# Kernel tuning notes

Hardware: AMD Instinct MI355X
Metric: run time of the kernel (lower is better)

## Reference

```python
"""Hybrid decoder trunk: 4 layers of parallel head groups (HGRN2 gated linear recurrence | native sparse attention).

Inputs:  x (BATCH, SEQ, D_MODEL) float32 residual stream; p (DEPTH, BATCH, SEQ, 256) per-layer input embeddings; learned params.
Output:  (BATCH, SEQ, D_MODEL) float32.
Per layer: h += W_out [ HGRN2 group * silu(z_hg) | NSA group * silu(z_nsa) ]; h += sigmoid(W_pg rmsnorm(h)) * (W_pp p[i]).
"""
import jax, jax.numpy as jnp
from jax import lax
import numpy as np

D_MODEL = 1024
BATCH = 4
SEQ = 4096
DEPTH = 4

D_MIX = D_MODEL
HG_HEADS = 4
HG_DK = 128
HG_DV = 128
HG_W = HG_HEADS * HG_DV
HG_CHUNK = 64
NSA_HEADS = 8
NSA_KV_HEADS = 2
NSA_DH = 64
NSA_G = NSA_HEADS // NSA_KV_HEADS
NSA_W = NSA_HEADS * NSA_DH
KV_W = NSA_KV_HEADS * NSA_DH
CMP_BLOCK = 32
CMP_STRIDE = 16
CMP_HIDDEN = 128
SLC_BLOCK = 64
SLC_TOPK = 16
SLC_Q_BLOCK = 64
WINDOW = 512
Q_BLOCK = 128
FORCE_SCORE = 1e4
ROPE_THETA = 500000.0
ROPE_DIM = NSA_DH // 4
PLE_DIM = 256
RMS_EPS = 1e-6
IN_SPLITS = (HG_W,) * 5 + (NSA_W,) + (KV_W,) * 6 + (3 * NSA_HEADS, NSA_W)
IN_COLS = 5 * HG_W + NSA_W + 6 * KV_W + 3 * NSA_HEADS + NSA_W


def rmsnorm(x, g):
    xf = x.astype(jnp.float32)
    var = jnp.mean(xf * xf, axis=-1, keepdims=True)
    return (xf * lax.rsqrt(var + RMS_EPS)).astype(x.dtype) * g


def masked_softmax(s, mask):
    s = jnp.where(mask, s.astype(jnp.float32), -jnp.inf)
    m = jnp.max(s, axis=-1, keepdims=True)
    m = jnp.where(jnp.isfinite(m), m, 0.0)
    e = jnp.where(mask, jnp.exp(s - m), 0.0)
    return e / jnp.maximum(jnp.sum(e, axis=-1, keepdims=True), 1e-30)


def rope_tables(seq):
    pos = jnp.arange(seq, dtype=jnp.float32)
    inv = ROPE_THETA ** (-jnp.arange(0, ROPE_DIM, 2, dtype=jnp.float32) / ROPE_DIM)
    ang = pos[:, None] * inv[None, :]
    return jnp.cos(ang), jnp.sin(ang)


def partial_rope(x, cos, sin):
    half = ROPE_DIM // 2
    x1, x2, xp = x[..., :half], x[..., half:ROPE_DIM], x[..., ROPE_DIM:]
    c = cos.astype(x.dtype)
    s = sin.astype(x.dtype)
    return jnp.concatenate([x1 * c - x2 * s, x1 * s + x2 * c, xp], axis=-1)


def heads(a, n):
    B, T, W = a.shape
    return a.reshape(B, T, n, W // n).transpose(0, 2, 1, 3)


def hgrn2_chunkwise(q, log_f, k, v):
    """S_t = diag(f_t) S_{t-1} + k_t v_t^T (k = 1 - f), o_t = S_t^T q_t. q,log_f,k [B,H,T,DK], v [B,H,T,DV]."""
    B, H, T, DK = q.shape
    DV = v.shape[-1]
    C = HG_CHUNK
    N = T // C

    def to_chunks(a):
        return jnp.moveaxis(a.reshape(B, H, N, C, a.shape[-1]), 2, 0)

    causal = jnp.tril(jnp.ones((C, C), dtype=bool))[:, :, None]

    def step(S, inp):
        qi, lfi, ki, vi = inp
        b = jnp.cumsum(lfi.astype(jnp.float32), axis=-2)
        diff = b[..., :, None, :] - b[..., None, :, :]
        decay = jnp.exp(jnp.where(causal, diff, -jnp.inf))
        A = jnp.einsum('bhtd,bhsd,bhtsd->bhts', qi, ki, decay)
        o = jnp.einsum('bhts,bhsv->bhtv', A, vi) + jnp.einsum('bhtd,bhdv->bhtv', qi * jnp.exp(b), S)
        b_last = b[..., -1:, :]
        S_new = jnp.exp(b_last[..., 0, :])[..., None] * S + jnp.einsum(
            'bhsd,bhsv->bhdv', ki * jnp.exp(b_last - b), vi)
        return S_new, o

    S0 = jnp.zeros((B, H, DK, DV), jnp.float32)
    _, o = lax.scan(step, S0, (to_chunks(q), to_chunks(log_f), to_chunks(k), to_chunks(v)))
    return jnp.moveaxis(o, 0, 2).reshape(B, H, T, DV).astype(v.dtype)


def compress(kv, pe, w1, w2):
    """Overlapping blocks (length CMP_BLOCK, stride CMP_STRIDE) -> one token via MLP with intra-block pos. emb."""
    B, G, T, dh = kv.shape
    NC = (T - CMP_BLOCK) // CMP_STRIDE + 1
    idx = jnp.arange(NC)[:, None] * CMP_STRIDE + jnp.arange(CMP_BLOCK)[None, :]
    blocks = kv[:, :, idx, :] + pe
    flat = blocks.reshape(B, G, NC, CMP_BLOCK * dh)
    return jax.nn.silu(flat @ w1) @ w2


def window_attn(q, k, v, scale):
    """Sliding-window causal attention over banded key blocks. q [B,KVH,G,T,dh], k,v [B,KVH,T,dh]."""
    B, KVH, G, T, dh = q.shape
    NB = T // Q_BLOCK
    NW = WINDOW // Q_BLOCK
    pad = ((0, 0), (0, 0), (WINDOW, 0), (0, 0))
    kb = jnp.pad(k, pad).reshape(B, KVH, NB + NW, Q_BLOCK, dh)
    vb = jnp.pad(v, pad).reshape(B, KVH, NB + NW, Q_BLOCK, dh)
    band_k = jnp.concatenate([kb[:, :, i:i + NB] for i in range(NW + 1)], axis=3)
    band_v = jnp.concatenate([vb[:, :, i:i + NB] for i in range(NW + 1)], axis=3)
    qb = q.reshape(B, KVH, G, NB, Q_BLOCK, dh)
    s = jnp.einsum('bgnxqd,bgxkd->bgnxqk', qb, band_k) * scale
    qpos = jnp.arange(NB)[:, None] * Q_BLOCK + jnp.arange(Q_BLOCK)[None, :]
    kpos = jnp.arange(NB)[:, None] * Q_BLOCK - WINDOW + jnp.arange((NW + 1) * Q_BLOCK)[None, :]
    d = qpos[:, :, None] - kpos[:, None, :]
    mask = (d >= 0) & (d < WINDOW) & (kpos[:, None, :] >= 0)
    p = masked_softmax(s, mask)
    o = jnp.einsum('bgnxqk,bgxkd->bgnxqd', p.astype(v.dtype), band_v)
    return o.reshape(B, KVH, G, T, dh)


def selected_attn(q, k, v, sel, scale):
    """Attention over GATHERED top-k selection blocks. q [B,KVH,G,T,dh], k,v [B,KVH,T,dh], sel [B,KVH,T,K]."""
    B, KVH, G, T, dh = q.shape
    K = sel.shape[-1]
    NB = T // SLC_Q_BLOCK
    qb = jnp.moveaxis(q.reshape(B, KVH, G, NB, SLC_Q_BLOCK, dh), 3, 0)
    sb = jnp.moveaxis(sel.reshape(B, KVH, NB, SLC_Q_BLOCK, K), 2, 0)
    t0 = jnp.arange(NB) * SLC_Q_BLOCK
    bi = jnp.arange(B)[:, None, None, None]
    gi = jnp.arange(KVH)[None, :, None, None]

    def one(args):
        qx, sx, s0 = args
        tok = (sx[..., None] * SLC_BLOCK + jnp.arange(SLC_BLOCK)).reshape(B, KVH, SLC_Q_BLOCK, K * SLC_BLOCK)
        kg = k[bi, gi, tok]
        vg = v[bi, gi, tok]
        s = jnp.einsum('bgnqd,bgqkd->bgnqk', qx, kg) * scale
        qpos = s0 + jnp.arange(SLC_Q_BLOCK)
        mask = (tok <= qpos[:, None])[:, :, None]
        p = masked_softmax(s, mask)
        return jnp.einsum('bgnqk,bgqkd->bgnqd', p.astype(vg.dtype), vg)

    o = lax.map(one, (qb, sb, t0))
    return jnp.moveaxis(o, 0, 3).reshape(B, KVH, G, T, dh)


def setup_inputs(seed: int = 0) -> dict:
    key = jax.random.key(seed)
    ks = jax.random.split(key, 16)
    n = jax.random.normal
    f32 = jnp.float32
    return {
        "x": n(ks[0], (BATCH, SEQ, D_MODEL), f32),
        "p": n(ks[1], (DEPTH, BATCH, SEQ, PLE_DIM), f32),
        "norm_g": 1.0 + 0.05 * n(ks[2], (DEPTH, D_MODEL), f32),
        "w_in": n(ks[3], (DEPTH, D_MODEL, IN_COLS), f32) * D_MODEL ** -0.5,
        "hgrn_lb": 0.5 * n(ks[4], (DEPTH, HG_HEADS * HG_DK), f32),
        "hgrn_onorm_g": 1.0 + 0.05 * n(ks[5], (DEPTH, HG_DV), f32),
        "nsa_qnorm_g": 1.0 + 0.05 * n(ks[6], (DEPTH, NSA_DH), f32),
        "nsa_knorm_g": 1.0 + 0.05 * n(ks[7], (DEPTH, 3, NSA_DH), f32),
        "cmp_pe": 0.1 * n(ks[8], (DEPTH, 2, CMP_BLOCK, NSA_DH), f32),
        "cmp_w1": n(ks[9], (DEPTH, 2, CMP_BLOCK * NSA_DH, CMP_HIDDEN), f32) * (CMP_BLOCK * NSA_DH) ** -0.5,
        "cmp_w2": n(ks[10], (DEPTH, 2, CMP_HIDDEN, NSA_DH), f32) * CMP_HIDDEN ** -0.5,
        "w_out": n(ks[11], (DEPTH, D_MIX, D_MODEL), f32) * (0.5 * D_MIX ** -0.5),
        "ple_norm_g": 1.0 + 0.05 * n(ks[12], (DEPTH, D_MODEL), f32),
        "w_pg": n(ks[13], (DEPTH, D_MODEL, D_MODEL), f32) * D_MODEL ** -0.5,
        "w_pp": n(ks[14], (DEPTH, PLE_DIM, D_MODEL), f32) * (0.5 * PLE_DIM ** -0.5),
    }


def reference(x, p, norm_g, w_in, hgrn_lb, hgrn_onorm_g, nsa_qnorm_g, nsa_knorm_g,
              cmp_pe, cmp_w1, cmp_w2, w_out, ple_norm_g, w_pg, w_pp):
    B, T, _ = x.shape
    KVH, G, dh = NSA_KV_HEADS, NSA_G, NSA_DH
    scale = dh ** -0.5
    split_points = np.cumsum(IN_SPLITS)[:-1].tolist()

    cos, sin = rope_tables(T)
    lb_all = jnp.cumsum(jax.nn.softmax(hgrn_lb.astype(jnp.float32), axis=0), axis=0)
    lb_all = lb_all - lb_all[0]

    NC = (T - CMP_BLOCK) // CMP_STRIDE + 1
    NSB = T // SLC_BLOCK
    top_k = min(SLC_TOPK, NSB)
    c_tok = jnp.arange(NC)[:, None] * CMP_STRIDE + jnp.arange(CMP_BLOCK)[None, :]
    overlap = jnp.mean((c_tok[..., None] // SLC_BLOCK == jnp.arange(NSB)).astype(jnp.float32), axis=1)
    c_end = jnp.arange(NC) * CMP_STRIDE + CMP_BLOCK - 1
    cmp_mask = c_end[None, :] <= jnp.arange(T)[:, None]
    cur = (jnp.arange(T) // SLC_BLOCK)[:, None]
    jb = jnp.arange(NSB)[None, :]
    forced = (jb == 0) | (jb == cur) | (jb == cur - 1)
    eligible = jb <= cur

    h = x
    for i in range(DEPTH):
        xn = rmsnorm(h, norm_g[i])
        proj = xn @ w_in[i]
        (hq, hf, hi, hgo, hz, nq, kcm, vcm, ksl, vsl, kwn, vwn, ngate, nz) = jnp.split(proj, split_points, axis=-1)

        lb = lb_all[i].reshape(HG_HEADS, 1, HG_DK)
        fl = heads(hf, HG_HEADS).astype(jnp.float32)
        log_f = jnp.logaddexp(jnp.log(lb), jnp.log1p(-lb) + jax.nn.log_sigmoid(fl))
        k_hg = (1.0 - lb) * jax.nn.sigmoid(-fl)
        o_hg = hgrn2_chunkwise(heads(hq, HG_HEADS), log_f, k_hg, heads(hi, HG_HEADS))
        o_hg = rmsnorm(o_hg, hgrn_onorm_g[i]).transpose(0, 2, 1, 3).reshape(B, T, HG_W)
        y_hg = o_hg * jax.nn.sigmoid(hgo) * jax.nn.silu(hz)

        qn = rmsnorm(heads(nq, NSA_HEADS), nsa_qnorm_g[i])
        q_nope = qn.reshape(B, KVH, G, T, dh)
        q_rope = partial_rope(qn, cos, sin).reshape(B, KVH, G, T, dh)

        kc = rmsnorm(compress(heads(kcm, KVH), cmp_pe[i, 0], cmp_w1[i, 0], cmp_w2[i, 0]), nsa_knorm_g[i, 0])
        vc = compress(heads(vcm, KVH), cmp_pe[i, 1], cmp_w1[i, 1], cmp_w2[i, 1])
        s_cmp = jnp.einsum('bgntd,bgcd->bgntc', q_nope, kc) * scale
        p_cmp = masked_softmax(s_cmp, cmp_mask)
        o_cmp = jnp.einsum('bgntc,bgcd->bgntd', p_cmp.astype(vc.dtype), vc)

        imp = jnp.einsum('bgntc,cj->bgtj', p_cmp, overlap)
        score = jnp.where(forced, FORCE_SCORE, jnp.where(eligible, imp, -1.0))
        _, sel = lax.top_k(score, top_k)
        k_sl = partial_rope(rmsnorm(heads(ksl, KVH), nsa_knorm_g[i, 1]), cos, sin)
        o_slc = selected_attn(q_rope, k_sl, heads(vsl, KVH), sel, scale)

        k_wn = partial_rope(rmsnorm(heads(kwn, KVH), nsa_knorm_g[i, 2]), cos, sin)
        o_win = window_attn(q_rope, k_wn, heads(vwn, KVH), scale)

        gates = jax.nn.sigmoid(ngate).reshape(B, T, 3, KVH, G).transpose(2, 0, 3, 4, 1)[..., None]
        o_nsa = gates[0] * o_cmp + gates[1] * o_slc + gates[2] * o_win
        o_nsa = o_nsa.reshape(B, NSA_HEADS, T, dh).transpose(0, 2, 1, 3).reshape(B, T, NSA_W)
        y_nsa = o_nsa * jax.nn.silu(nz)

        h = h + jnp.concatenate([y_hg, y_nsa], axis=-1) @ w_out[i]

        gate = jax.nn.sigmoid(rmsnorm(h, ple_norm_g[i]) @ w_pg[i])
        h = h + gate * (p[i] @ w_pp[i])
    return h
```

## Files before the change

### kernel.hip

```cpp
#include <hip/hip_runtime.h>
#include <stdint.h>
#include <cstdio>

constexpr int D_MODEL = 1024, BATCH = 4, SEQ = 4096, DEPTH = 4, MROWS = BATCH * SEQ;
constexpr int HG_HEADS = 4, HG_DK = 128, HG_DV = 128, HG_W = 512;
constexpr int NSA_HEADS = 8, KVH = 2, DH = 64, GRP = 4, NSA_W = 512, KV_W = 128;
constexpr int CMP_BLOCK = 32, CMP_STRIDE = 16, CMP_HIDDEN = 128, SLC_BLOCK = 64, SLC_TOPK = 16, WINDOW = 512;
constexpr int NC = (SEQ - CMP_BLOCK) / CMP_STRIDE + 1;
constexpr int NSB = SEQ / SLC_BLOCK;
constexpr int PLE = 256;
constexpr int IN_COLS = 4376;
constexpr int NPROJ = 4608;
constexpr int PP = 4480;
constexpr float RMS_EPS = 1e-6f;
constexpr int C_HQ = 0, C_HF = 512, C_HI = 1024, C_HGO = 1536, C_HZ = 2048, C_NQ = 2560, C_KCM = 3072, C_VCM = 3200,
              C_KSL = 3328, C_VSL = 3456, C_KWN = 3584, C_VWN = 3712, C_NGATE = 3840, C_NZ = 3968;
constexpr int SRC_NGATE_END = 3864;

typedef unsigned short bf16;
#define LAS __attribute__((address_space(3)))
__device__ __forceinline__ float bf2f(bf16 v) { return __uint_as_float((unsigned)v << 16); }
__device__ __forceinline__ unsigned f2bf(float f) { unsigned u = __float_as_uint(f); return (u + 0x7fffu + ((u >> 16) & 1u)) >> 16; }
__device__ __forceinline__ unsigned pk2(float lo, float hi) { return f2bf(lo) | (f2bf(hi) << 16); }
__device__ __forceinline__ float sigmoidf_(float x) { return 1.f / (1.f + expf(-x)); }
__device__ __forceinline__ float siluf_(float x) { return x * sigmoidf_(x); }
__device__ __forceinline__ float fast_sigmoid(float x) { return __builtin_amdgcn_rcpf(1.f + __builtin_amdgcn_exp2f(-1.4426950408889634f * x)); }

namespace pg8 {
#define PG8_LAS __attribute__((address_space(3)))
typedef unsigned short bf16_t;
typedef short bf16x8 __attribute__((ext_vector_type(8)));
typedef float f32x4 __attribute__((ext_vector_type(4)));
typedef unsigned u32x4 __attribute__((ext_vector_type(4)));
constexpr int BM = 256, BK = 64, HALF = 128, HTB = HALF * BK * 2  , STAGE_BYTES = 8 * HTB, NXCD = 8, WGM = 8;

__host__ __device__ __forceinline__ int lds_byte(int r, int c) { const int st = (r >> 4) * 2 + (c >> 5), rr = r & 15, cc = c & 31, ob = rr * 64 + cc * 2; return st * 1024 + (ob ^ (((ob >> 9) & 1) << 5)); }
__host__ __device__ __forceinline__ void stage_rc(int b, int& R, int& C) { const int st = b / 1024, sb = b % 1024, swz = sb ^ (((sb >> 9) & 1) << 5); R = (st >> 1) * 16 + swz / 64; C = (st & 1) * 32 + (swz % 64) / 2; }
__host__ __device__ __forceinline__ int perm32(int rho) { const int n = rho >> 4, i = rho & 15; return 8 * (i >> 2) + 4 * n + (i & 3); }

struct Unit { int pm, pn; };
struct Gemm { const bf16_t* A; const bf16_t* Bt; int M, N, K; };

struct StaticOrder {
    int nM, nN, nwg, G, c;
    __host__ __device__ void init(int M, int N, int G_, int c_) { nM = M / BM; nN = N / BM; nwg = nM * nN; G = G_; c = c_; }
    __host__ __device__ bool next(int i, Unit& u) const {
        const long L = (long)i * G + c; if (L >= nwg) return false;
        int wgid = (int)L; { const int q = nwg / NXCD, r = nwg % NXCD, xcd = wgid % NXCD, off = wgid / NXCD; wgid = (xcd < r ? xcd * (q + 1) : r * (q + 1) + (xcd - r) * q) + off; }
        const int nig = WGM * nN, gid = wgid / nig, fm = gid * WGM, gsz = (nM - fm) < WGM ? (nM - fm) : WGM;
        u.pm = fm + ((wgid % nig) % gsz); u.pn = (wgid % nig) / gsz; return true;
    }
    __device__ __forceinline__ void a_ready(const Unit&) const {}
    __device__ __forceinline__ void done(const Unit&) const {}
};

__device__ __forceinline__ unsigned cvt_pk_bf16(float lo, float hi) { unsigned r; asm volatile("v_cvt_pk_bf16_f32 %0, %1, %2" : "=v"(r) : "v"(lo), "v"(hi)); return r; }
template <class Epi, class Sched, bool ALIGN_EPI = false, bool SP2 = false>
__device__ __forceinline__ void gemm_phase(PG8_LAS unsigned char* lds, const Gemm g, const Sched& S, const Epi& E) {
    const int tid = threadIdx.x, wid = __builtin_amdgcn_readfirstlane(tid >> 6), lane = tid & 63, wr = wid >> 2, wc = wid & 3, fr = lane & 15, fq = lane >> 4;
    const int K = g.K, nt = K / BK;
    unsigned voffA[2], voffB[2];
#pragma unroll
    for (int i = 0; i < 2; ++i) { int R, C; stage_rc(tid * 16 + i * 8192, R, C); const int Rb = Epi::PERM ? ((R & ~31) + perm32(R & 31)) : R;
        voffA[i] = (unsigned)(R * K + C) * 2u; voffB[i] = (unsigned)(Rb * K + C) * 2u; }
    const size_t kstep = (size_t)(BK * 2);
    const size_t hstep = (size_t)HALF * K * 2;
    const size_t tstep = 2 * hstep;
    const unsigned ldsw = (unsigned)wid * 1024u;
    const int aoff = lds_byte(wr * 64 + fr, fq * 8), boff = lds_byte(wc * 32 + fr, fq * 8);
#define PG8_SA(b, h) (((b) * 2 + (h)) * HTB)
#define PG8_SB(b, h) ((4 + (b) * 2 + (h)) * HTB)
#define PG8_STAGE(bufoff, gbase, voff) do { _Pragma("unroll") for (int _i = 0; _i < 2; ++_i) \
        __builtin_amdgcn_global_load_lds((const unsigned*)((const char*)(gbase) + (voff)[_i]), (PG8_LAS unsigned*)(lds + (bufoff) + ldsw + _i * 8192), 16, 0, 0); } while (0)
#define PG8_LDA(dst, b, h) do { _Pragma("unroll") for (int m = 0; m < 4; ++m) _Pragma("unroll") for (int k = 0; k < 2; ++k) dst[m][k] = *(const PG8_LAS bf16x8*)(lds + PG8_SA(b, h) + aoff + m * 2048 + k * 1024); } while (0)
#define PG8_LDB(dst, b, h) do { _Pragma("unroll") for (int n = 0; n < 2; ++n) _Pragma("unroll") for (int k = 0; k < 2; ++k) dst[n][k] = *(const PG8_LAS bf16x8*)(lds + PG8_SB(b, h) + boff + n * 2048 + k * 1024); } while (0)
#define PG8_MMA(ai, bj, At, Bt) do { __builtin_amdgcn_s_setprio(1); _Pragma("unroll") for (int m = 0; m < 4; ++m) _Pragma("unroll") for (int n = 0; n < 2; ++n) _Pragma("unroll") for (int k = 0; k < 2; ++k) \
        acc[ai][bj][m][n] = __builtin_amdgcn_mfma_f32_16x16x32_bf16(Bt[n][k], At[m][k], acc[ai][bj][m][n], 0, 0, 0); __builtin_amdgcn_s_setprio(0); } while (0)
#define PG8_WAIT_V(n) asm volatile("s_waitcnt vmcnt(" #n ")" ::: "memory")
#define PG8_WAIT_L(n) asm volatile("s_waitcnt lgkmcnt(" #n ")" ::: "memory")
#define PG8_BAR __builtin_amdgcn_s_barrier()
#define PG8_SCHED __builtin_amdgcn_sched_barrier(0)
    Unit cur, nxt; int ui = 0;
    if (!S.next(0, cur)) return;
    f32x4 acc[2][2][4][2];
#pragma unroll
    for (int a = 0; a < 2; ++a)
#pragma unroll
        for (int b = 0; b < 2; ++b)
#pragma unroll
            for (int m = 0; m < 4; ++m)
#pragma unroll
                for (int n = 0; n < 2; ++n) acc[a][b][m][n] = (f32x4){0.f, 0.f, 0.f, 0.f};
    bf16x8 At[4][2], B0[2][2], B1[2][2];
    const char* cA = (const char*)g.A + (size_t)cur.pm * tstep; const char* cB = (const char*)g.Bt + (size_t)cur.pn * tstep;
    S.a_ready(cur);
    if constexpr (SP2) {
        PG8_STAGE(PG8_SB(0, 0), cB, voffB); PG8_STAGE(PG8_SB(0, 1), cB + hstep, voffB); PG8_STAGE(PG8_SA(0, 0), cA, voffA); PG8_STAGE(PG8_SA(0, 1), cA + hstep, voffA);
        if (wr == 1) PG8_BAR;
        PG8_WAIT_V(2); PG8_BAR;
        PG8_STAGE(PG8_SB(1, 0), cB + kstep, voffB); PG8_STAGE(PG8_SA(1, 0), cA + kstep, voffA); PG8_STAGE(PG8_SB(1, 1), cB + hstep + kstep, voffB);
        PG8_WAIT_V(6); PG8_BAR;
    } else {
        PG8_STAGE(PG8_SB(0, 0), cB, voffB); PG8_STAGE(PG8_SA(0, 0), cA, voffA); PG8_STAGE(PG8_SB(0, 1), cB + hstep, voffB); PG8_STAGE(PG8_SA(0, 1), cA + hstep, voffA);
        if (wr == 1) PG8_BAR;
        PG8_WAIT_V(4); PG8_BAR;
        PG8_STAGE(PG8_SB(1, 0), cB + kstep, voffB); PG8_STAGE(PG8_SA(1, 0), cA + kstep, voffA); PG8_STAGE(PG8_SB(1, 1), cB + hstep + kstep, voffB);
        PG8_WAIT_V(6); PG8_BAR;
    }
    for (;;) {
        const bool has_next = S.next(ui + 1, nxt);
        const char* nA = has_next ? (const char*)g.A + (size_t)nxt.pm * tstep : cA; const char* nB = has_next ? (const char*)g.Bt + (size_t)nxt.pn * tstep : cB;
        for (int t = 0; t < nt; t += 2) {
            const bool last = (t == nt - 2);
            const char* a1 = cA + (size_t)(t + 1) * kstep;
            const char* a2 = last ? nA : cA + (size_t)(t + 2) * kstep; const char* b2 = last ? nB : cB + (size_t)(t + 2) * kstep;
            const char* a3 = a2 + kstep; const char* b3 = b2 + kstep;
            if (last && has_next) S.a_ready(nxt);
            if constexpr (SP2) {
            PG8_LDB(B0, 0, 0); PG8_LDB(B1, 0, 1); PG8_SCHED; PG8_LDA(At, 0, 0); PG8_STAGE(PG8_SA(1, 1), a1 + hstep, voffA);
            PG8_WAIT_V(8); PG8_WAIT_L(0); PG8_BAR; PG8_MMA(0, 0, At, B0); PG8_MMA(0, 1, At, B1); PG8_BAR; PG8_SCHED;
            PG8_LDA(At, 0, 1); PG8_STAGE(PG8_SB(0, 0), b2, voffB); PG8_STAGE(PG8_SB(0, 1), b2 + hstep, voffB); PG8_STAGE(PG8_SA(0, 0), a2, voffA);
            PG8_WAIT_V(8); PG8_WAIT_L(0); PG8_BAR; PG8_MMA(1, 0, At, B0); PG8_MMA(1, 1, At, B1); PG8_BAR; PG8_SCHED;
            PG8_LDB(B0, 1, 0); PG8_LDB(B1, 1, 1); PG8_SCHED; PG8_LDA(At, 1, 0); PG8_STAGE(PG8_SA(0, 1), a2 + hstep, voffA);
            PG8_WAIT_V(8); PG8_WAIT_L(0); PG8_BAR; PG8_MMA(0, 0, At, B0); PG8_MMA(0, 1, At, B1); PG8_BAR; PG8_SCHED;
            PG8_LDA(At, 1, 1); PG8_STAGE(PG8_SB(1, 0), b3, voffB); PG8_STAGE(PG8_SB(1, 1), b3 + hstep, voffB); PG8_STAGE(PG8_SA(1, 0), a3, voffA);
            PG8_WAIT_V(8); PG8_WAIT_L(0); PG8_BAR; PG8_MMA(1, 0, At, B0); PG8_MMA(1, 1, At, B1); PG8_BAR; PG8_SCHED;
            } else {
            PG8_LDB(B0, 0, 0); PG8_SCHED; PG8_LDA(At, 0, 0); PG8_STAGE(PG8_SA(1, 1), a1 + hstep, voffA);
            PG8_WAIT_L(8); PG8_BAR; PG8_WAIT_L(0); PG8_MMA(0, 0, At, B0); PG8_BAR; PG8_SCHED;
            PG8_LDB(B1, 0, 1); PG8_STAGE(PG8_SB(0, 0), b2, voffB);
            PG8_BAR; PG8_WAIT_L(0); PG8_MMA(0, 1, At, B1); PG8_BAR;
            PG8_LDA(At, 0, 1); PG8_STAGE(PG8_SA(0, 0), a2, voffA);
            PG8_BAR; PG8_WAIT_L(0); PG8_MMA(1, 0, At, B0); PG8_BAR; PG8_SCHED;
            PG8_STAGE(PG8_SB(0, 1), b2 + hstep, voffB);
            PG8_WAIT_V(6); PG8_BAR; PG8_MMA(1, 1, At, B1); PG8_BAR;
            PG8_LDB(B0, 1, 0); PG8_SCHED; PG8_LDA(At, 1, 0); PG8_STAGE(PG8_SA(0, 1), a2 + hstep, voffA);
            PG8_WAIT_L(8); PG8_BAR; PG8_WAIT_L(0); PG8_MMA(0, 0, At, B0); PG8_BAR; PG8_SCHED;
            PG8_LDB(B1, 1, 1); PG8_STAGE(PG8_SB(1, 0), b3, voffB);
            PG8_BAR; PG8_WAIT_L(0); PG8_MMA(0, 1, At, B1); PG8_BAR;
            PG8_LDA(At, 1, 1); PG8_STAGE(PG8_SA(1, 0), a3, voffA);
            PG8_BAR; PG8_WAIT_L(0); PG8_MMA(1, 0, At, B0); PG8_BAR; PG8_SCHED;
            PG8_STAGE(PG8_SB(1, 1), b3 + hstep, voffB);
            PG8_WAIT_V(6); PG8_BAR; PG8_MMA(1, 1, At, B1); PG8_BAR;
            }
        }
        if constexpr (ALIGN_EPI) { if (wr == 0) PG8_BAR; }
        if constexpr (!Epi::AFTER_DRAIN) { E(acc, cur, wr, wc, fr, fq); S.done(cur); }
        if (!has_next) break;
#pragma unroll
        for (int a = 0; a < 2; ++a)
#pragma unroll
            for (int b = 0; b < 2; ++b)
#pragma unroll
                for (int m = 0; m < 4; ++m)
#pragma unroll
                    for (int n = 0; n < 2; ++n) acc[a][b][m][n] = (f32x4){0.f, 0.f, 0.f, 0.f};
        cur = nxt; cA = nA; cB = nB; ++ui;
        if constexpr (ALIGN_EPI) { if (wr == 1) PG8_BAR; }
    }
    PG8_WAIT_V(0);
    if constexpr (!ALIGN_EPI) { if (wr == 0) PG8_BAR; }
    PG8_BAR;
    if constexpr (Epi::AFTER_DRAIN) { E.fused(acc, cur, wr, wc, fr, fq, lds, wid, lane); S.done(cur); }
#undef PG8_SA
#undef PG8_SB
#undef PG8_STAGE
#undef PG8_LDA
#undef PG8_LDB
#undef PG8_MMA
#undef PG8_WAIT_V
#undef PG8_WAIT_L
#undef PG8_BAR
#undef PG8_SCHED
}
}

namespace pg8 {
typedef unsigned u32x2 __attribute__((ext_vector_type(2)));
__device__ __forceinline__ float row_rstd(const float* rs, int row) {
    const f32x4* p = (const f32x4*)(rs + (size_t)row * 16);
    const f32x4 a = p[0], b = p[1], c = p[2], d = p[3];
    const float s = ((a[0] + a[1]) + (a[2] + a[3])) + ((b[0] + b[1]) + (b[2] + b[3])) + ((c[0] + c[1]) + (c[2] + c[3])) + ((d[0] + d[1]) + (d[2] + d[3]));
    return rsqrtf(s * (1.0f / 1024.0f) + 1e-6f);
}
struct EpiProj {
    static constexpr bool PERM = true, AFTER_DRAIN = false;
    bf16_t* O; int ldc; const float* rs; int ncols_store;
    __device__ __forceinline__ void operator()(const f32x4 (&acc)[2][2][4][2], const Unit& u, int wr, int wc, int fr, int fq) const {
        const int row0 = u.pm * BM + wr * 64 + fr, col0 = u.pn * BM + wc * 32 + 8 * fq;
#pragma unroll
        for (int ai = 0; ai < 2; ++ai)
#pragma unroll
            for (int m = 0; m < 4; ++m) {
                const int row = row0 + ai * HALF + m * 16;
                const float sc = rs ? row_rstd(rs, row) : 1.0f;
                bf16_t* rowp = O + (size_t)row * ldc + col0;
#pragma unroll
                for (int bj = 0; bj < 2; ++bj) {
                    if (col0 + bj * HALF < ncols_store) {
                        const f32x4 v0 = acc[ai][bj][m][0] * sc, v1 = acc[ai][bj][m][1] * sc;
                        u32x4 w; w.x = cvt_pk_bf16(v0[0], v0[1]); w.y = cvt_pk_bf16(v0[2], v0[3]); w.z = cvt_pk_bf16(v1[0], v1[1]); w.w = cvt_pk_bf16(v1[2], v1[3]);
                        *(u32x4*)(rowp + bj * HALF) = w;
                    }
                }
            }
    }
};
struct EpiHnew {
    static constexpr bool PERM = false, AFTER_DRAIN = false;
    float* H; bf16_t* HN; float* RS;
    __device__ __forceinline__ void operator()(const f32x4 (&acc)[2][2][4][2], const Unit& u, int wr, int wc, int fr, int fq) const {
        const int row0 = u.pm * BM + wr * 64 + fr, col0 = u.pn * BM + wc * 32 + 4 * fq;
#pragma unroll
        for (int ai = 0; ai < 2; ++ai)
#pragma unroll
            for (int m = 0; m < 4; ++m) {
                const int row = row0 + ai * HALF + m * 16;
                const size_t off = (size_t)row * 1024 + col0;
                float ss = 0.f;
#pragma unroll
                for (int bj = 0; bj < 2; ++bj)
#pragma unroll
                    for (int n = 0; n < 2; ++n) {
                        const f32x4 h4 = *(const f32x4*)(H + off + bj * HALF + n * 16);
                        const f32x4 v = h4 + acc[ai][bj][m][n];
                        *(f32x4*)(H + off + bj * HALF + n * 16) = v;
                        u32x2 w; w.x = cvt_pk_bf16(v[0], v[1]); w.y = cvt_pk_bf16(v[2], v[3]);
                        *(u32x2*)(HN + off + bj * HALF + n * 16) = w;
                        ss += (v[0] * v[0] + v[1] * v[1]) + (v[2] * v[2] + v[3] * v[3]);
                    }
                ss += __shfl_xor(ss, 16); ss += __shfl_xor(ss, 32);
                if (fq == 0) RS[(size_t)row * 16 + u.pn * 4 + wc] = ss;
            }
    }
};
struct EpiPle {
    static constexpr bool PERM = false, AFTER_DRAIN = false;
    float* H; bf16_t* HB; const float* RSi; float* RSo; const bf16_t* PPb;
    __device__ __forceinline__ void operator()(const f32x4 (&acc)[2][2][4][2], const Unit& u, int wr, int wc, int fr, int fq) const {
        const int row0 = u.pm * BM + wr * 64 + fr, col0 = u.pn * BM + wc * 32 + 4 * fq;
#pragma unroll
        for (int ai = 0; ai < 2; ++ai)
#pragma unroll
            for (int m = 0; m < 4; ++m) {
                const int row = row0 + ai * HALF + m * 16;
                const size_t off = (size_t)row * 1024 + col0;
                const float sc = row_rstd(RSi, row);
                float ss = 0.f;
#pragma unroll
                for (int bj = 0; bj < 2; ++bj)
#pragma unroll
                    for (int n = 0; n < 2; ++n) {
                        const f32x4 h4 = *(const f32x4*)(H + off + bj * HALF + n * 16);
                        const u32x2 pw = *(const u32x2*)(PPb + off + bj * HALF + n * 16);
                        const f32x4 a = acc[ai][bj][m][n] * sc;
                        f32x4 v;
                        v[0] = h4[0] + fast_sigmoid(a[0]) * __uint_as_float(pw.x << 16);
                        v[1] = h4[1] + fast_sigmoid(a[1]) * __uint_as_float(pw.x & 0xffff0000u);
                        v[2] = h4[2] + fast_sigmoid(a[2]) * __uint_as_float(pw.y << 16);
                        v[3] = h4[3] + fast_sigmoid(a[3]) * __uint_as_float(pw.y & 0xffff0000u);
                        *(f32x4*)(H + off + bj * HALF + n * 16) = v;
                        if (HB) { u32x2 w; w.x = cvt_pk_bf16(v[0], v[1]); w.y = cvt_pk_bf16(v[2], v[3]); *(u32x2*)(HB + off + bj * HALF + n * 16) = w; }
                        ss += (v[0] * v[0] + v[1] * v[1]) + (v[2] * v[2] + v[3] * v[3]);
                    }
                if (RSo) {
                    ss += __shfl_xor(ss, 16); ss += __shfl_xor(ss, 32);
                    if (fq == 0) RSo[(size_t)row * 16 + u.pn * 4 + wc] = ss;
                }
            }
    }
};
}

constexpr int GEMM_LDS = 147456;
struct GemmArgs { const bf16* A; const bf16* Bt; int M, N, K, mode; bf16* O16; float* H; const float* RSi; float* RSo; const bf16* PPb; };

__global__ void __launch_bounds__(512, 2) k_gemm_phase(GemmArgs a) {
    extern __shared__ __attribute__((aligned(16))) unsigned char lds[];
    pg8::Gemm g{a.A, a.Bt, a.M, a.N, a.K};
    pg8::StaticOrder S; S.init(a.M, a.N, gridDim.x, blockIdx.x);
    LAS unsigned char* l = (LAS unsigned char*)lds;
    if (a.mode == 0) { pg8::EpiProj E{a.O16, PP, a.RSi, PP}; pg8::gemm_phase<pg8::EpiProj, pg8::StaticOrder, true, true>(l, g, S, E); }
    else if (a.mode == 1) { pg8::EpiProj E{a.O16, 1024, nullptr, 1024}; pg8::gemm_phase<pg8::EpiProj, pg8::StaticOrder, true, true>(l, g, S, E); }
    else if (a.mode == 2) { pg8::EpiHnew E{a.H, a.O16, a.RSo}; pg8::gemm_phase<pg8::EpiHnew, pg8::StaticOrder, true, true>(l, g, S, E); }
    else { pg8::EpiPle E{a.H, a.O16, a.RSi, a.RSo, a.PPb}; pg8::gemm_phase<pg8::EpiPle, pg8::StaticOrder, true, true>(l, g, S, E); }
}

__device__ __forceinline__ int map_col(int n, int remap) { return (remap && n >= SRC_NGATE_END) ? n + 104 : n; }
__global__ void __launch_bounds__(256) k_transpose_w(const float* __restrict__ W, int K, int N, bf16* __restrict__ WT, const float* __restrict__ gk, int remap) {
    __shared__ float scr_all[4][64 * 33];
    const int lane = threadIdx.x & 63, wave = threadIdx.x >> 6;
    float* scr = scr_all[wave];
    const int nblk = (N + 31) / 32, nitems = (K / 64) * nblk;
    for (int item = blockIdx.x * 4 + wave; item < nitems; item += gridDim.x * 4) {
        const int kb = item / nblk, nb = item % nblk, k0 = 64 * kb, n0 = 32 * nb;
        for (int i = 0; i < 32; ++i) {
            const int kk = 2 * i + (lane >> 5), n = n0 + (lane & 31);
            float v = (n < N) ? W[(size_t)(k0 + kk) * N + n] : 0.f;
            if (gk) v *= gk[k0 + kk];
            scr[kk * 33 + (lane & 31)] = v;
        }
        asm volatile("s_waitcnt lgkmcnt(0)" ::: "memory");
        const int c = lane & 7;
        for (int j = 0; j < 4; ++j) {
            const int nl = (lane >> 3) + 8 * j, n = n0 + nl;
            if (n < N) {
                const float* s = scr + (8 * c) * 33 + nl;
                uint4 o; o.x = pk2(s[0 * 33], s[1 * 33]); o.y = pk2(s[2 * 33], s[3 * 33]); o.z = pk2(s[4 * 33], s[5 * 33]); o.w = pk2(s[6 * 33], s[7 * 33]);
                *(uint4*)(WT + (size_t)map_col(n, remap) * K + k0 + 8 * c) = o;
            }
        }
        asm volatile("s_waitcnt lgkmcnt(0)" ::: "memory");
    }
}
__global__ void __launch_bounds__(256) k_prep_x(const float* __restrict__ x, float* __restrict__ h, bf16* __restrict__ HB, float* __restrict__ RS) {
    const int lane = threadIdx.x & 63, row = blockIdx.x * 4 + (threadIdx.x >> 6);
    const float4* xr = (const float4*)(x + (size_t)row * D_MODEL) + lane;
    float4* hr = (float4*)(h + (size_t)row * D_MODEL) + lane;
    uint2* br = (uint2*)(HB + (size_t)row * D_MODEL) + lane;
    float ss = 0.f;
#pragma unroll
    for (int j = 0; j < 4; ++j) {
        const float4 v = xr[64 * j];
        hr[64 * j] = v;
        uint2 w; w.x = pk2(v.x, v.y); w.y = pk2(v.z, v.w); br[64 * j] = w;
        ss += (v.x * v.x + v.y * v.y) + (v.z * v.z + v.w * v.w);
    }
    for (int o = 32; o > 0; o >>= 1) ss += __shfl_xor(ss, o);
    if (lane < 16) RS[(size_t)row * 16 + lane] = (lane == 0) ? ss : 0.f;
}
__global__ void k_f32_to_bf16(const float* __restrict__ src, bf16* __restrict__ dst, int n4) {
    int i = blockIdx.x * blockDim.x + threadIdx.x;
    if (i >= n4) return;
    const float4 v = ((const float4*)src)[i];
    uint2 w; w.x = pk2(v.x, v.y); w.y = pk2(v.z, v.w);
    ((uint2*)dst)[i] = w;
}
__global__ void k_tables(const float* __restrict__ hgrn_lb, float* __restrict__ lb_all, float* __restrict__ ropec, float* __restrict__ ropes) {
    int i = blockIdx.x * blockDim.x + threadIdx.x;
    if (i < HG_W) {
        float v0 = hgrn_lb[i], v1 = hgrn_lb[HG_W + i], v2 = hgrn_lb[2 * HG_W + i], v3 = hgrn_lb[3 * HG_W + i];
        float m = fmaxf(fmaxf(v0, v1), fmaxf(v2, v3));
        v0 = expf(v0 - m); v1 = expf(v1 - m); v2 = expf(v2 - m); v3 = expf(v3 - m);
        float s = v0 + v1 + v2 + v3;
        lb_all[i] = 0.f; lb_all[HG_W + i] = v1 / s; lb_all[2 * HG_W + i] = v1 / s + v2 / s; lb_all[3 * HG_W + i] = v1 / s + v2 / s + v3 / s;
    }
    if (i < SEQ * 8) {
        int t = i >> 3, j = i & 7;
        double inv = pow(500000.0, -(double)(2 * j) / 16.0);
        double ang = (double)t * inv;
        ropec[i] = (float)cos(ang);
        ropes[i] = (float)sin(ang);
    }
}
namespace att {
using bf16x8 = __attribute__((ext_vector_type(8))) short;
using s16x4 = __attribute__((ext_vector_type(4))) short;
using f32x16 = __attribute__((ext_vector_type(16))) float;
using u32x4 = __attribute__((ext_vector_type(4))) unsigned;
constexpr int NW = 8, QBLK = 32, KVBLK = 64;
__device__ __forceinline__ int crow(int r, int hi) { return (r & 3) + 8 * (r >> 2) + 4 * hi; }
#define SBAR() __builtin_amdgcn_sched_barrier(0)
constexpr int NSLOT = 3, SLOTB = 8192;
constexpr int LDS_K = 0, LDS_V = NSLOT * SLOTB, LDS_WS = 2 * NSLOT * SLOTB, LDS_OST = LDS_WS + NW * 64 * 4, LDS_IMP = LDS_OST + NW * 4096, LDS_BYTES = LDS_IMP + 65536;
constexpr float C2 = 0.125f * 1.4426950408889634f;
__device__ __forceinline__ void glds16(const void* gsrc, unsigned lds_dst) { unsigned keep;
  asm volatile("s_mov_b32 %0, m0\n\ts_mov_b32 m0, %2\n\ts_nop 0\n\tglobal_load_lds_dwordx4 %1, off\n\ts_mov_b32 m0, %0" : "=&s"(keep) : "v"(gsrc), "s"(lds_dst) : "memory"); }
__device__ __forceinline__ float max3f(float a, float b, float c) { float r; asm("v_max3_f32 %0, %1, %2, %3" : "=v"(r) : "v"(a), "v"(b), "v"(c)); return r; }
__device__ __forceinline__ float max2f(float a, float b) { float r; asm("v_max_f32_e32 %0, %1, %2" : "=v"(r) : "v"(a), "v"(b)); return r; }
__device__ __forceinline__ float fadd_s(float a, float b) { float r; asm("v_add_f32_e32 %0, %1, %2" : "=v"(r) : "v"(a), "v"(b)); return r; }
__device__ __forceinline__ float fsub_s(float a, float b) { float r; asm("v_sub_f32_e32 %0, %1, %2" : "=v"(r) : "v"(a), "v"(b)); return r; }
typedef float f32x2_t __attribute__((ext_vector_type(2))); typedef __bf16 bf16x2_t __attribute__((ext_vector_type(2)));
__device__ __forceinline__ unsigned cvtpk_s(float lo, float hi) { f32x2_t v = {lo, hi}; bf16x2_t b = __builtin_convertvector(v, bf16x2_t); return __builtin_bit_cast(unsigned, b); }
#define WAIT_BAR(N) asm volatile("s_waitcnt vmcnt(" #N ") lgkmcnt(0)\n\ts_barrier" ::: "memory")

__device__ __forceinline__ void qkt(f32x16& p0, f32x16& p1, const char* Kslot, const bf16x8* qr, const f32x16& negm, int r32, int hi) {
  const char* kb = Kslot + hi * 1024 + r32 * 16;
#pragma unroll
  for (int d0 = 0; d0 < 4; ++d0) {
    const bf16x8 b0 = *reinterpret_cast<const bf16x8*>(kb + d0 * 2048);
    const bf16x8 b1 = *reinterpret_cast<const bf16x8*>(kb + d0 * 2048 + 512);
    if (d0 == 0) { p0 = __builtin_amdgcn_mfma_f32_32x32x16_bf16(b0, qr[0], negm, 0, 0, 0); p1 = __builtin_amdgcn_mfma_f32_32x32x16_bf16(b1, qr[0], negm, 0, 0, 0); }
    else { p0 = __builtin_amdgcn_mfma_f32_32x32x16_bf16(b0, qr[d0], p0, 0, 0, 0); p1 = __builtin_amdgcn_mfma_f32_32x32x16_bf16(b1, qr[d0], p1, 0, 0, 0); } }
}
typedef __attribute__((address_space(3))) const char* lds_cptr;
typedef short v4i16_t __attribute__((ext_vector_type(4)));
__device__ __forceinline__ void kload8(bf16x8* kf, lds_cptr kp) {
  kf[0] = *(const __attribute__((address_space(3))) bf16x8*)(kp);        kf[1] = *(const __attribute__((address_space(3))) bf16x8*)(kp + 512);
  kf[2] = *(const __attribute__((address_space(3))) bf16x8*)(kp + 2048); kf[3] = *(const __attribute__((address_space(3))) bf16x8*)(kp + 2560);
  kf[4] = *(const __attribute__((address_space(3))) bf16x8*)(kp + 4096); kf[5] = *(const __attribute__((address_space(3))) bf16x8*)(kp + 4608);
  kf[6] = *(const __attribute__((address_space(3))) bf16x8*)(kp + 6144); kf[7] = *(const __attribute__((address_space(3))) bf16x8*)(kp + 6656);
}
__device__ __forceinline__ void kload2(bf16x8* kf, lds_cptr kp, int j) { kf[2 * j] = *(const __attribute__((address_space(3))) bf16x8*)(kp + j * 2048); kf[2 * j + 1] = *(const __attribute__((address_space(3))) bf16x8*)(kp + j * 2048 + 512); }
__device__ __forceinline__ s16x4 vtr(lds_cptr p) { return __builtin_bit_cast(s16x4, __builtin_amdgcn_ds_read_tr16_b64_v4i16((__attribute__((address_space(3))) v4i16_t*)p)); }
__device__ __forceinline__ float rowmax(const f32x16& p0, const f32x16& p1) {
  float a = max3f(p0[0], p0[1], p1[0]), b = max3f(p0[2], p0[3], p1[1]); a = max3f(a, p1[2], p1[3]);
#pragma unroll
  for (int r = 4; r < 16; r += 4) { a = max3f(a, p0[r], p0[r + 1]); b = max3f(b, p0[r + 2], p0[r + 3]); a = max3f(a, p1[r], p1[r + 1]); b = max3f(b, p1[r + 2], p1[r + 3]); }
  const float m = max2f(a, b);
  auto rr = __builtin_amdgcn_permlane32_swap(__float_as_uint(m), __float_as_uint(m), false, false);
  return max2f(__uint_as_float(rr[0]), __uint_as_float(rr[1]));
}
__device__ __forceinline__ void pv(f32x16* o, int vb, bf16x8 pa0, bf16x8 pa1, bf16x8 pa2, bf16x8 pa3) {
#pragma unroll
  for (int d0 = 0; d0 < 2; ++d0) { s16x4 lo[4], hi[4];
#pragma unroll
    for (int ks = 0; ks < 4; ++ks) {
      asm volatile("ds_read_b64_tr_b16 %0,%1 offset:%c2" : "=&v"(lo[ks]) : "v"(vb), "i"(d0 * 4096 + ks * 1024) : "memory");
      asm volatile("ds_read_b64_tr_b16 %0,%1 offset:%c2" : "=&v"(hi[ks]) : "v"(vb), "i"(d0 * 4096 + ks * 1024 + 512) : "memory"); }
    asm volatile("s_waitcnt lgkmcnt(0)" ::: "memory"); SBAR();
#define PK(k) (bf16x8){lo[k][0], lo[k][1], lo[k][2], lo[k][3], hi[k][0], hi[k][1], hi[k][2], hi[k][3]}
    o[d0] = __builtin_amdgcn_mfma_f32_32x32x16_bf16(pa0, PK(0), o[d0], 0, 0, 0);
    o[d0] = __builtin_amdgcn_mfma_f32_32x32x16_bf16(pa1, PK(1), o[d0], 0, 0, 0);
    o[d0] = __builtin_amdgcn_mfma_f32_32x32x16_bf16(pa2, PK(2), o[d0], 0, 0, 0);
    o[d0] = __builtin_amdgcn_mfma_f32_32x32x16_bf16(pa3, PK(3), o[d0], 0, 0, 0);
#undef PK
  }
}
__device__ __forceinline__ void mask_gt(f32x16& p0, f32x16& p1, int thr, int hi) {
  const float NEG = -INFINITY; const int th = thr - 4 * hi;
#pragma unroll
  for (int r = 0; r < 16; ++r) { const int kc = (r & 3) + 8 * (r >> 2); if (kc > th) p0[r] = NEG; if (kc + 32 > th) p1[r] = NEG; }
}
__device__ __forceinline__ void mask_both(f32x16& p0, f32x16& p1, int tg, int tl, int hi) {
  const float NEG = -INFINITY; const int g = tg - 4 * hi, l = tl - 4 * hi;
#pragma unroll
  for (int r = 0; r < 16; ++r) { const int kc = (r & 3) + 8 * (r >> 2); if (kc > g || kc <= l) p0[r] = NEG; if (kc + 32 > g || kc + 32 <= l) p1[r] = NEG; }
}
struct AttnIO {
  bf16* P;
  const bf16* KC;
  const bf16* VC;
  bf16* Y;
  bf16* T2;
  unsigned long long* selmask;
  const float* ropec; const float* ropes;
  int pass;
};

template <int MODE, int THRL>
__device__ __forceinline__ void attn_unit(int b, int kvh, int qb, const AttnIO& io, char* shm) {
  const int tid = threadIdx.x, lane = tid & 63, r32 = lane & 31, hi = lane >> 5; const int wid = __builtin_amdgcn_readfirstlane(tid >> 6);
  const int head = kvh * 4 + (wid >> 1);
  const long rowbase = (long)b * SEQ; const int q0 = qb * 64 + (wid & 1) * 32;
  const int ql = (wid & 1) * 32 + r32;
  const int tq = qb * 64 + ql;
  const bf16* Qw = io.P + (rowbase + q0) * PP + C_NQ + head * 64;
  const bf16* Kh; const bf16* Vh; long kpitch, vpitch;
  if (MODE == 0) { Kh = io.P + rowbase * PP + C_KSL + kvh * 64; Vh = io.P + rowbase * PP + C_VSL + kvh * 64; kpitch = PP; vpitch = PP; }
  else if (MODE == 1) { Kh = io.P + rowbase * PP + C_KWN + kvh * 64; Vh = io.P + rowbase * PP + C_VWN + kvh * 64; kpitch = PP; vpitch = PP; }
  else { Kh = io.KC + (long)(b * KVH + kvh) * 256 * 64; Vh = (io.pass == 0) ? io.VC + (long)(b * KVH + kvh) * 256 * 64 : io.VC; kpitch = 64; vpitch = 64; }
  const int NTr = (MODE == 0) ? qb + 1 : (MODE == 1) ? ((qb < 8 ? qb : 8) + 1) : 4;
  const int NT = (NTr < 4) ? 4 : ((NTr + 1) & ~1);
#define MEMTILE(i) ((MODE == 0) ? ((i) < qb ? (i) : qb) : (MODE == 1) ? ((qb - (i)) > 0 ? (qb - (i)) : 0) : (i))
  const unsigned lds0 = (unsigned)(uintptr_t)shm;
  float* wsf = (float*)(shm + LDS_WS) + wid * 64;
  const bf16* ksrc = Kh + (long)lane * kpitch + wid * 8;
  const bf16* vsrc = Vh + (long)(16 * (wid & 3) + (lane >> 2)) * vpitch + (wid >> 2) * 32 + (lane & 3) * 8;
  const unsigned kdst = lds0 + LDS_K + wid * 1024, vdst = lds0 + LDS_V + wid * 1024;
#define DMA_K(t, slot) glds16(ksrc + (long)MEMTILE(t) * KVBLK * kpitch, (unsigned)__builtin_amdgcn_readfirstlane(kdst + (slot)))
#define DMA_V(t, slot) glds16(vsrc + (long)MEMTILE(t) * KVBLK * vpitch, (unsigned)__builtin_amdgcn_readfirstlane(vdst + (slot)))
  const int vb0 = (int)(lds0 + LDS_V) + ((lane >> 4) & 1) * 32 + (lane & 3) * 8 + (4 * hi + ((lane & 15) >> 2)) * 64;
  const char* Kbase = shm + LDS_K; bf16x8 kf[8];
  const lds_cptr shm3 = (lds_cptr)shm; const lds_cptr kp0 = shm3 + LDS_K + hi * 1024 + r32 * 16; const lds_cptr vp0 = shm3 + LDS_V + ((lane >> 4) & 1) * 32 + (lane & 3) * 8 + (4 * hi + ((lane & 15) >> 2)) * 64;
  DMA_K(0, 0); DMA_V(0, 0); DMA_K(1, SLOTB);
  bf16x8 qr[4];
#pragma unroll
  for (int d0 = 0; d0 < 4; ++d0) qr[d0] = *reinterpret_cast<const bf16x8*>(&Qw[(long)r32 * PP + d0 * 16 + hi * 8]);
  if (MODE != 2) {
    const u32x4 own = __builtin_bit_cast(u32x4, qr[0]);
    u32x4 par;
#pragma unroll
    for (int k = 0; k < 4; ++k) { auto rr = __builtin_amdgcn_permlane32_swap(own[k], own[k], false, false); par[k] = hi ? rr[0] : rr[1]; }
    const float4 c0 = *(const float4*)(io.ropec + (size_t)tq * 8), c1 = *(const float4*)(io.ropec + (size_t)tq * 8 + 4);
    const float4 s0 = *(const float4*)(io.ropes + (size_t)tq * 8), s1 = *(const float4*)(io.ropes + (size_t)tq * 8 + 4);
    const float cs[8] = {c0.x, c0.y, c0.z, c0.w, c1.x, c1.y, c1.z, c1.w}, sn[8] = {s0.x, s0.y, s0.z, s0.w, s1.x, s1.y, s1.z, s1.w};
    const float sg = hi ? 1.f : -1.f;
    u32x4 res;
#pragma unroll
    for (int k = 0; k < 4; ++k) {
      const float oa = __uint_as_float(own[k] << 16), ob = __uint_as_float(own[k] & 0xffff0000u);
      const float pa = __uint_as_float(par[k] << 16), pb = __uint_as_float(par[k] & 0xffff0000u);
      res[k] = cvtpk_s(oa * cs[2 * k] + sg * pa * sn[2 * k], ob * cs[2 * k + 1] + sg * pb * sn[2 * k + 1]);
    }
    qr[0] = __builtin_bit_cast(bf16x8, res);
  }
  unsigned mlo = 0xffffffffu, mhi_ = 0xffffffffu;
  if (MODE == 0) { const unsigned long long mk = io.selmask[(size_t)(b * KVH + kvh) * SEQ + tq]; mlo = (unsigned)mk; mhi_ = (unsigned)(mk >> 32); }
  int cmaxc = 0; if (MODE == 2) { cmaxc = (tq - 31) >> 4; if (cmaxc < 0) cmaxc = 0; }
  float mhat = 0.f, l_reg = 0.f; f32x16 o[2]; o[0] = f32x16{}; o[1] = f32x16{}; f32x16 negm = f32x16{}; asm volatile("" : "+v"(negm));
#define BMASK(P0, P1, t) do { \
    if (MODE == 0) { if ((t) >= qb) mask_gt(P0, P1, tq - 64 * (t), hi); } \
    else if (MODE == 1) { mask_both(P0, P1, ((t) == 0) ? ql : 1000, ((t) > qb) ? 1000 : ql + 64 * (t) - 512, hi); } \
    else { mask_gt(P0, P1, cmaxc - 64 * (t), hi); } } while (0)
#define NEGSEL(t) do { if (MODE == 0) { const int ti_ = ((t) < qb) ? (t) : qb; const unsigned w_ = (ti_ < 32) ? mlo : mhi_; const bool on_ = (w_ >> (ti_ & 31)) & 1u; \
      const float nm_ = on_ ? -mhat : -INFINITY; _Pragma("unroll") for (int r = 0; r < 16; ++r) negm[r] = nm_; asm volatile("" : "+v"(negm)); } } while (0)
  bool resc = false;
#define START(P0, P1) do { const float rm = rowmax(P0, P1); resc = false; \
    { const float dl = rm; mhat = fadd_s(mhat, dl); \
      _Pragma("unroll") for (int r = 0; r < 16; ++r) { P0[r] = fsub_s(P0[r], dl); P1[r] = fsub_s(P1[r], dl); } \
      _Pragma("unroll") for (int r = 0; r < 16; ++r) negm[r] = -mhat; asm volatile("" : "+v"(negm)); } \
    _Pragma("unroll") for (int r = 0; r < 16; ++r) P0[r] = __builtin_amdgcn_exp2f(P0[r]); } while (0)
#define RESC() do { if (resc) { asm volatile("s_waitcnt lgkmcnt(0)" ::: "memory"); \
      _Pragma("unroll") for (int d_ = 0; d_ < 2; ++d_) _Pragma("unroll") for (int r = 0; r < 16; ++r) o[d_][r] *= wsf[crow(r, hi)]; } } while (0)
  f32x16 pA0, pA1, pB0, pB1;
  int sl_prev = 0, sl_cur = 0, sl_next = SLOTB;
#define ROT() do { sl_prev = sl_cur; sl_cur = sl_next; sl_next = (sl_next == (NSLOT - 1) * SLOTB) ? 0 : sl_next + SLOTB; } while (0)
  DMA_K(2, 2 * SLOTB);
  WAIT_BAR(3);
  qkt(pA0, pA1, Kbase, qr, negm, r32, hi); asm volatile("s_nop 15\n\ts_nop 7" : "+v"(pA0), "+v"(pA1)); BMASK(pA0, pA1, 0);
  START(pA0, pA1);
  _Pragma("unroll") for (int r = 0; r < 16; ++r) pA1[r] = __builtin_amdgcn_exp2f(pA1[r]);
  WAIT_BAR(0);
  DMA_K(3, 0); DMA_V(1, SLOTB);
  ROT();
  kload8(kf, kp0 + sl_cur);
  WAIT_BAR(2);
  s16x4 vlo[8], vhi[8]; u32x4 pw0, pw1, pw2, pw3;
#define PKW(P, B) cvtpk_s(P[B], P[B + 1])
#define PAF(k) __builtin_bit_cast(bf16x8, pw##k)
#define VFR(i) (bf16x8){vlo[i][0], vlo[i][1], vlo[i][2], vlo[i][3], vhi[i][0], vhi[i][1], vhi[i][2], vhi[i][3]}
#define PIN(x) asm volatile("" : "+v"(x))
#define MX3(a, b, c) __builtin_fmaxf(__builtin_fmaxf((a), (b)), (c))
#define GAPA(MF, A0, A1, A2, A3, W0, W1, PW) do { MF; sacc += A0; sacc += A1; sacc += A2; sacc += A3; PIN(sacc); W0; W1; PIN(PW); SBAR(); } while (0)
#define EX(v) __builtin_amdgcn_exp2f(v)
#define GAPB(MF, X, B) do { MF; X[B] = EX(X[B]); X[B + 1] = EX(X[B + 1]); X[B + 2] = EX(X[B + 2]); X[B + 3] = EX(X[B + 3]); PIN(X); SBAR(); } while (0)
#define VRD(i) do { vlo[i] = vtr(vp_ + (((i) >> 2) * 4096 + ((i) & 3) * 1024)); vhi[i] = vtr(vp_ + (((i) >> 2) * 4096 + ((i) & 3) * 1024 + 512)); } while (0)
#define KRD(G, j) do { if (G) { kload2(kf, kp0 + sl_next, j); SBAR(); } } while (0)
#define STEP(C0, C1, P0, P1, t, GK, GV, GL, BAND) do { SBAR(); \
    NEGSEL(t); SBAR(); \
    const lds_cptr vp_ = vp0 + sl_prev; \
    VRD(0); SBAR(); float sacc = (P0[0] + P0[1]); \
    GAPA(C0 = __builtin_amdgcn_mfma_f32_32x32x16_bf16(kf[0], qr[0], negm, 0, 0, 0), P0[2], P0[3], P0[4], P0[5],     pw0[0] = PKW(P0, 0), pw0[1] = PKW(P0, 2), pw0); \
    VRD(4); SBAR(); GAPA(C1 = __builtin_amdgcn_mfma_f32_32x32x16_bf16(kf[1], qr[0], negm, 0, 0, 0), P0[6], P0[7], P0[8], P0[9],     pw0[2] = PKW(P0, 4), pw0[3] = PKW(P0, 6), pw0); \
    VRD(1); SBAR(); GAPA(C0 = __builtin_amdgcn_mfma_f32_32x32x16_bf16(kf[2], qr[1], C0, 0, 0, 0),   P0[10], P0[11], P0[12], P0[13], pw1[0] = PKW(P0, 8), pw1[1] = PKW(P0, 10), pw1); \
    VRD(5); SBAR(); GAPA(C1 = __builtin_amdgcn_mfma_f32_32x32x16_bf16(kf[3], qr[1], C1, 0, 0, 0),   P0[14], P0[15], P1[0], P1[1],   pw1[2] = PKW(P0, 12), pw1[3] = PKW(P0, 14), pw1); \
    VRD(2); SBAR(); GAPA(C0 = __builtin_amdgcn_mfma_f32_32x32x16_bf16(kf[4], qr[2], C0, 0, 0, 0),   P1[2], P1[3], P1[4], P1[5],     pw2[0] = PKW(P1, 0), pw2[1] = PKW(P1, 2), pw2); \
    VRD(6); SBAR(); GAPA(C1 = __builtin_amdgcn_mfma_f32_32x32x16_bf16(kf[5], qr[2], C1, 0, 0, 0),   P1[6], P1[7], P1[8], P1[9],     pw2[2] = PKW(P1, 4), pw2[3] = PKW(P1, 6), pw2); \
    VRD(3); SBAR(); GAPA(C0 = __builtin_amdgcn_mfma_f32_32x32x16_bf16(kf[6], qr[3], C0, 0, 0, 0),   P1[10], P1[11], P1[12], P1[13], pw3[0] = PKW(P1, 8), pw3[1] = PKW(P1, 10), pw3); \
    VRD(7); SBAR(); GAPA(C1 = __builtin_amdgcn_mfma_f32_32x32x16_bf16(kf[7], qr[3], C1, 0, 0, 0),   P1[14], P1[15], 0.f, 0.f,       pw3[2] = PKW(P1, 12), pw3[3] = PKW(P1, 14), pw3); \
    l_reg += sacc; \
    if (GK) { DMA_K((t) + 3, sl_cur); } if (GV) { DMA_V((t) + 1, sl_next); } \
    if (BAND) { BMASK(C0, C1, t); } \
    { float a = MX3(C0[0], C0[1], C1[0]), b = MX3(C0[2], C0[3], C1[1]); a = MX3(a, C1[2], C1[3]); \
      _Pragma("unroll") for (int r = 4; r < 16; r += 4) { a = MX3(a, C0[r], C0[r + 1]); b = MX3(b, C0[r + 2], C0[r + 3]); a = MX3(a, C1[r], C1[r + 1]); b = MX3(b, C1[r + 2], C1[r + 3]); } \
      float rm = __builtin_fmaxf(a, b); { auto rr = __builtin_amdgcn_permlane32_swap(__float_as_uint(rm), __float_as_uint(rm), false, false); rm = __builtin_fmaxf(__uint_as_float(rr[0]), __uint_as_float(rr[1])); } \
      resc = false; \
      if (__builtin_expect(__any(rm > (float)THRL), 0)) { const float dl = __builtin_fmaxf(rm, 0.f); mhat += dl; \
        _Pragma("unroll") for (int r = 0; r < 16; ++r) { C0[r] -= dl; C1[r] -= dl; } \
        _Pragma("unroll") for (int r = 0; r < 16; ++r) negm[r] = -mhat; asm volatile("" : "+v"(negm)); \
        const float f = __builtin_amdgcn_exp2f(-dl); l_reg *= f; if (hi == 0) wsf[r32] = f; resc = true; } } \
    SBAR(); \
    GAPB(o[0] = __builtin_amdgcn_mfma_f32_32x32x16_bf16(PAF(0), VFR(0), o[0], 0, 0, 0), C0, 0); \
    GAPB(o[1] = __builtin_amdgcn_mfma_f32_32x32x16_bf16(PAF(0), VFR(4), o[1], 0, 0, 0), C0, 4); \
    KRD(GL, 0); GAPB(o[0] = __builtin_amdgcn_mfma_f32_32x32x16_bf16(PAF(1), VFR(1), o[0], 0, 0, 0), C0, 8); \
    KRD(GL, 1); GAPB(o[1] = __builtin_amdgcn_mfma_f32_32x32x16_bf16(PAF(1), VFR(5), o[1], 0, 0, 0), C0, 12); \
    KRD(GL, 2); GAPB(o[0] = __builtin_amdgcn_mfma_f32_32x32x16_bf16(PAF(2), VFR(2), o[0], 0, 0, 0), C1, 0); \
    KRD(GL, 3); GAPB(o[1] = __builtin_amdgcn_mfma_f32_32x32x16_bf16(PAF(2), VFR(6), o[1], 0, 0, 0), C1, 4); \
    GAPB(o[0] = __builtin_amdgcn_mfma_f32_32x32x16_bf16(PAF(3), VFR(3), o[0], 0, 0, 0), C1, 8); \
    GAPB(o[1] = __builtin_amdgcn_mfma_f32_32x32x16_bf16(PAF(3), VFR(7), o[1], 0, 0, 0), C1, 12); \
    } while (0)
  int t = 1;
#pragma nounroll
  for (; t + 5 < NT; t += 2) {
    STEP(pB0, pB1, pA0, pA1, t, true, true, true, false);     WAIT_BAR(2); RESC(); ROT();
    STEP(pA0, pA1, pB0, pB1, t + 1, true, true, true, false); WAIT_BAR(2); RESC(); ROT();
  }
#define ENDW(tt) do { if ((tt) + 3 < NT) { WAIT_BAR(2); } else if ((tt) + 2 < NT) { WAIT_BAR(1); } else { WAIT_BAR(0); } } while (0)
#pragma nounroll
  for (; t + 1 < NT; t += 2) {
    STEP(pB0, pB1, pA0, pA1, t, (t + 3 < NT), (t + 1 < NT), (t + 1 < NT), true);       ENDW(t);     RESC(); ROT();
    STEP(pA0, pA1, pB0, pB1, t + 1, (t + 4 < NT), (t + 2 < NT), (t + 2 < NT), true);   ENDW(t + 1); RESC(); ROT();
  }
  STEP(pB0, pB1, pA0, pA1, NT - 1, false, false, false, true); RESC();
  { float sacc = pB0[0] + pB0[1]; _Pragma("unroll") for (int r = 2; r < 16; ++r) sacc += pB0[r]; _Pragma("unroll") for (int r = 0; r < 16; ++r) sacc += pB1[r]; l_reg += sacc;
    pw0 = (u32x4){PKW(pB0, 0), PKW(pB0, 2), PKW(pB0, 4), PKW(pB0, 6)}; pw1 = (u32x4){PKW(pB0, 8), PKW(pB0, 10), PKW(pB0, 12), PKW(pB0, 14)}; pw2 = (u32x4){PKW(pB1, 0), PKW(pB1, 2), PKW(pB1, 4), PKW(pB1, 6)}; pw3 = (u32x4){PKW(pB1, 8), PKW(pB1, 10), PKW(pB1, 12), PKW(pB1, 14)};
    SBAR(); pv(o, vb0 + sl_cur, PAF(0), PAF(1), PAF(2), PAF(3)); }
#undef PKW
#undef PAF
#undef VFR
#undef PIN
#undef MX3
#undef GAPA
#undef GAPB
#undef EX
#undef VRD
#undef KRD
#undef STEP
#undef ENDW
  { auto rr = __builtin_amdgcn_permlane32_swap(__float_as_uint(l_reg), __float_as_uint(l_reg), false, false); l_reg = __uint_as_float(rr[0]) + __uint_as_float(rr[1]); }
  if (hi == 0) wsf[32 + r32] = l_reg; asm volatile("s_waitcnt lgkmcnt(0)" ::: "memory");
  float rli[16];
#pragma unroll
  for (int r = 0; r < 16; ++r) rli[r] = __builtin_amdgcn_rcpf(wsf[32 + crow(r, hi)]);
  if (MODE == 2 && io.pass == 1) {
    float* imp = (float*)(shm + LDS_IMP) + ((wid >> 1) * 64 + (wid & 1) * 32) * 64;
#pragma unroll
    for (int r = 0; r < 16; ++r) { const int orow = crow(r, hi); const bool valid = (qb * 64 + (wid & 1) * 32 + orow) >= 31;
#pragma unroll
      for (int d0 = 0; d0 < 2; ++d0) imp[orow * 64 + d0 * 32 + r32] = valid ? o[d0][r] * rli[r] : 0.f; }
    asm volatile("s_waitcnt lgkmcnt(0)\n\ts_barrier" ::: "memory");
    const float* impb = (const float*)(shm + LDS_IMP);
    for (int k = 0; k < 8; ++k) {
      const int tl = wid * 8 + k, tt = qb * 64 + tl, cur = qb;
      float s = (impb[(0 * 64 + tl) * 64 + lane] + impb[(1 * 64 + tl) * 64 + lane]) + (impb[(2 * 64 + tl) * 64 + lane] + impb[(3 * 64 + tl) * 64 + lane]);
      const bool forced = (lane == 0) || (lane == cur) || (lane == cur - 1);
      s = forced ? 1e4f : ((lane <= cur) ? s : -1.0f);
      int rank = 0;
#pragma unroll
      for (int i = 0; i < 64; ++i) { const float si = __builtin_bit_cast(float, __builtin_amdgcn_readlane(__builtin_bit_cast(int, s), i)); rank += (si > s || (si == s && i < lane)) ? 1 : 0; }
      const unsigned long long m = __ballot(rank < 16);
      if (lane == 0) io.selmask[(size_t)(b * KVH + kvh) * SEQ + tt] = m;
    }
  } else {
    bf16* stg = (bf16*)(shm + LDS_OST) + wid * 2048;
#pragma unroll
    for (int r = 0; r < 16; ++r) { const int orow = crow(r, hi);
#pragma unroll
      for (int d0 = 0; d0 < 2; ++d0) stg[orow * 64 + d0 * 32 + r32] = (bf16)f2bf(o[d0][r] * rli[r]); }
    asm volatile("s_waitcnt lgkmcnt(0)" ::: "memory");
#pragma unroll
    for (int i = 0; i < 4; ++i) { const int row = i * 8 + (lane >> 3), ch = lane & 7;
      const u32x4 v = *(const u32x4*)(stg + row * 64 + ch * 8);
      const size_t grow = (size_t)(rowbase + q0 + row);
      const int tok = q0 + row;
      const bf16* pr = io.P + grow * PP;
      float ov[8];
#pragma unroll
      for (int k = 0; k < 4; ++k) { ov[2 * k] = __uint_as_float(v[k] << 16); ov[2 * k + 1] = __uint_as_float(v[k] & 0xffff0000u); }
      if (MODE == 2) {
        const float g0 = (tok >= 31) ? fast_sigmoid(bf2f(pr[C_NGATE + 0 * NSA_HEADS + head])) : 0.f;
        u32x4 w;
#pragma unroll
        for (int k = 0; k < 4; ++k) w[k] = cvtpk_s(g0 * ov[2 * k], g0 * ov[2 * k + 1]);
        *(u32x4*)(io.Y + grow * D_MODEL + HG_W + head * 64 + ch * 8) = w;
      } else if (MODE == 1) {
        const float g2 = fast_sigmoid(bf2f(pr[C_NGATE + 2 * NSA_HEADS + head]));
        u32x4 w;
#pragma unroll
        for (int k = 0; k < 4; ++k) w[k] = cvtpk_s(g2 * ov[2 * k], g2 * ov[2 * k + 1]);
        *(u32x4*)(io.T2 + grow * NSA_W + head * 64 + ch * 8) = w;
      } else {
        const float g1 = fast_sigmoid(bf2f(pr[C_NGATE + 1 * NSA_HEADS + head]));
        const u32x4 t1 = *(const u32x4*)(io.Y + grow * D_MODEL + HG_W + head * 64 + ch * 8);
        const u32x4 t2 = *(const u32x4*)(io.T2 + grow * NSA_W + head * 64 + ch * 8);
        const u32x4 nz = *(const u32x4*)(pr + C_NZ + head * 64 + ch * 8);
        u32x4 w;
#pragma unroll
        for (int k = 0; k < 4; ++k) {
          const float za = __uint_as_float(nz[k] << 16), zb = __uint_as_float(nz[k] & 0xffff0000u);
          const float ya = (__uint_as_float(t1[k] << 16) + __uint_as_float(t2[k] << 16) + g1 * ov[2 * k]) * za * fast_sigmoid(za);
          const float yb = (__uint_as_float(t1[k] & 0xffff0000u) + __uint_as_float(t2[k] & 0xffff0000u) + g1 * ov[2 * k + 1]) * zb * fast_sigmoid(zb);
          w[k] = cvtpk_s(ya, yb);
        }
        *(u32x4*)(io.Y + grow * D_MODEL + HG_W + head * 64 + ch * 8) = w;
      }
    }
  }
  asm volatile("s_waitcnt lgkmcnt(0)\n\ts_barrier" ::: "memory");
#undef DMA_K
#undef DMA_V
#undef MEMTILE
#undef BMASK
#undef NEGSEL
#undef START
#undef RESC
#undef ROT
}
#undef SBAR
#undef WAIT_BAR
}
namespace hg {
using bf16x8 = __attribute__((ext_vector_type(8))) short;
using f32x16 = __attribute__((ext_vector_type(16))) float;
constexpr int HG_NS = 4, HG_NG = SEQ / (64 * HG_NS);
constexpr int RS = 272;
constexpr int TS = 144;
constexpr int L_QD = 0, L_QR = L_QD + 64 * RS, L_KR = L_QR + 64 * RS, L_KDT = L_KR + 64 * RS, L_VT = L_KDT + 128 * TS, L_A = L_VT + 128 * TS,
              L_ST = L_A + 64 * TS, L_OST = L_ST + 128 * RS, L_BL = L_OST + 64 * RS, L_END = L_BL + 512;
__device__ __forceinline__ int crow(int r, int hi) { return (r & 3) + 8 * (r >> 2) + 4 * hi; }
__device__ __forceinline__ bf16x8 ldsfrag(const char* base, int row, int stride, int kbyte) { return *(const bf16x8*)(base + row * stride + kbyte); }
#define HG_MFMA(a, b, c) __builtin_amdgcn_mfma_f32_32x32x16_bf16(a, b, c, 0, 0, 0)

struct HgIO {
  const bf16* P; bf16* Y; const float* lb_l; const float* onorm_g;
  float* SLOC;
  float* DGL;
};

template <bool FULL>
__device__ __forceinline__ void chunk_prep(const HgIO& io, char* lds, size_t row, int h, int wid, int lane, const float* lbv, float* dgl) {
  const bf16* pr = io.P + row * PP;
  const uint4 f0 = *(const uint4*)(pr + C_HF + h * 128 + 16 * wid), f1 = *(const uint4*)(pr + C_HF + h * 128 + 16 * wid + 8);
  const uint4 v0 = *(const uint4*)(pr + C_HI + h * 128 + 16 * wid), v1 = *(const uint4*)(pr + C_HI + h * 128 + 16 * wid + 8);
  uint4 q0 = make_uint4(0, 0, 0, 0), q1 = q0;
  if (FULL) { q0 = *(const uint4*)(pr + C_HQ + h * 128 + 16 * wid); q1 = *(const uint4*)(pr + C_HQ + h * 128 + 16 * wid + 8); }
  const unsigned fw[8] = {f0.x, f0.y, f0.z, f0.w, f1.x, f1.y, f1.z, f1.w};
  const unsigned vw[8] = {v0.x, v0.y, v0.z, v0.w, v1.x, v1.y, v1.z, v1.w};
  const unsigned qw[8] = {q0.x, q0.y, q0.z, q0.w, q1.x, q1.y, q1.z, q1.w};
  float b[16], kk[16];
#pragma unroll
  for (int i = 0; i < 16; ++i) {
    const float fl = (i & 1) ? __uint_as_float(fw[i >> 1] & 0xffff0000u) : __uint_as_float(fw[i >> 1] << 16);
    const float sg = fast_sigmoid(fl);
    const float lb = lbv[i];
    const float f = lb + (1.f - lb) * sg;
    b[i] = __logf(f);
    kk[i] = (1.f - lb) * fast_sigmoid(-fl);
  }
#pragma unroll
  for (int o = 1; o < 64; o <<= 1) {
#pragma unroll
    for (int i = 0; i < 16; ++i) { const float t = __shfl_up(b[i], o); if (lane >= o) b[i] += t; }
  }
  float bl[16], rf[16];
#pragma unroll
  for (int i = 0; i < 16; ++i) { bl[i] = __shfl(b[i], 63); rf[i] = __shfl(b[i], 31); }
  if (lane == 63) {
    float* blp = (float*)(lds + L_BL) + 16 * wid;
#pragma unroll
    for (int i = 0; i < 16; ++i) { blp[i] = bl[i]; dgl[i] += bl[i]; }
  }
  unsigned short* kdt = (unsigned short*)(lds + L_KDT);
  unsigned short* vt = (unsigned short*)(lds + L_VT);
#pragma unroll
  for (int i = 0; i < 16; ++i) {
    const float kd = kk[i] * __expf(bl[i] - b[i]);
    kdt[(16 * wid + i) * (TS / 2) + lane] = (unsigned short)f2bf(kd);
    vt[(16 * wid + i) * (TS / 2) + lane] = (unsigned short)((i & 1) ? (vw[i >> 1] >> 16) : (vw[i >> 1] & 0xffffu));
  }
  if (FULL) {
    unsigned qd[8], qrr[8], krr[8];
#pragma unroll
    for (int i = 0; i < 16; i += 2) {
      const float qa = __uint_as_float(qw[i >> 1] << 16), qb = __uint_as_float(qw[i >> 1] & 0xffff0000u);
      qd[i >> 1] = pk2(qa * __expf(b[i]), qb * __expf(b[i + 1]));
      qrr[i >> 1] = pk2(qa * __expf(fminf(b[i] - rf[i], 80.f)), qb * __expf(fminf(b[i + 1] - rf[i + 1], 80.f)));
      krr[i >> 1] = pk2(kk[i] * __expf(fminf(rf[i] - b[i], 80.f)), kk[i + 1] * __expf(fminf(rf[i + 1] - b[i + 1], 80.f)));
    }
    uint4* dq = (uint4*)(lds + L_QD + lane * RS + 32 * wid);
    dq[0] = make_uint4(qd[0], qd[1], qd[2], qd[3]); dq[1] = make_uint4(qd[4], qd[5], qd[6], qd[7]);
    uint4* dr = (uint4*)(lds + L_QR + lane * RS + 32 * wid);
    dr[0] = make_uint4(qrr[0], qrr[1], qrr[2], qrr[3]); dr[1] = make_uint4(qrr[4], qrr[5], qrr[6], qrr[7]);
    uint4* dk = (uint4*)(lds + L_KR + lane * RS + 32 * wid);
    dk[0] = make_uint4(krr[0], krr[1], krr[2], krr[3]); dk[1] = make_uint4(krr[4], krr[5], krr[6], krr[7]);
  }
}

__device__ __forceinline__ void u_blocks(const char* lds, int wid, int l31, int hi, f32x16 (&u)[2]) {
  const int vb = wid & 3;
#pragma unroll
  for (int blk = 0; blk < 2; ++blk) {
    const int db = 2 * (wid >> 2) + blk;
    f32x16 acc = f32x16{};
#pragma unroll
    for (int ks = 0; ks < 4; ++ks) {
      const bf16x8 a = ldsfrag(lds + L_VT, vb * 32 + l31, TS, ks * 32 + hi * 16);
      const bf16x8 bb = ldsfrag(lds + L_KDT, db * 32 + l31, TS, ks * 32 + hi * 16);
      acc = HG_MFMA(a, bb, acc);
    }
    u[blk] = acc;
  }
}

__device__ __forceinline__ void hgrn_state_item(const HgIO& io, int item, char* lds) {
  const int tid = threadIdx.x, lane = tid & 63, l31 = lane & 31, hi = lane >> 5; const int wid = __builtin_amdgcn_readfirstlane(tid >> 6);
  const int bh = item / HG_NG, g = item % HG_NG, b = bh >> 2, h = bh & 3;
  float lbv[16];
#pragma unroll
  for (int i = 0; i < 16; ++i) lbv[i] = io.lb_l[h * 128 + 16 * wid + i];
  float dgl[16];
#pragma unroll
  for (int i = 0; i < 16; ++i) dgl[i] = 0.f;
  f32x16 S[2]; S[0] = f32x16{}; S[1] = f32x16{};
  for (int c = 0; c < HG_NS; ++c) {
    const size_t row = (size_t)b * SEQ + (size_t)(g * HG_NS + c) * 64 + lane;
    chunk_prep<false>(io, lds, row, h, wid, lane, lbv, dgl);
    __syncthreads();
    f32x16 u[2];
    u_blocks(lds, wid, l31, hi, u);
    const float* blp = (const float*)(lds + L_BL);
#pragma unroll
    for (int blk = 0; blk < 2; ++blk) {
      const float dec = __expf(blp[(2 * (wid >> 2) + blk) * 32 + l31]);
#pragma unroll
      for (int r = 0; r < 16; ++r) S[blk][r] = dec * S[blk][r] + u[blk][r];
    }
    __syncthreads();
  }
  float* dst = io.SLOC + ((size_t)(bh * HG_NG + g) * 8 + wid) * 2048;
#pragma unroll
  for (int blk = 0; blk < 2; ++blk)
#pragma unroll
    for (int r = 0; r < 16; ++r) dst[(blk * 16 + r) * 64 + lane] = S[blk][r];
  if (lane == 63) {
    float* dg = io.DGL + (size_t)(bh * HG_NG + g) * 128 + 16 * wid;
#pragma unroll
    for (int i = 0; i < 16; ++i) dg[i] = dgl[i];
  }
}

__device__ __forceinline__ void hgrn_scan_item(const HgIO& io, int item) {
  const int tid = threadIdx.x, bh = item >> 3, w = item & 7;
  float run[4] = {0.f, 0.f, 0.f, 0.f};
  for (int g = 0; g < HG_NG; ++g) {
    float* p = io.SLOC + ((size_t)(bh * HG_NG + g) * 8 + w) * 2048;
    const float* dg = io.DGL + (size_t)(bh * HG_NG + g) * 128;
#pragma unroll
    for (int k = 0; k < 4; ++k) {
      const int e = tid + 512 * k, blk = e >> 10, ln = e & 63;
      const int d = (2 * (w >> 2) + blk) * 32 + (ln & 31);
      const float loc = p[e];
      p[e] = run[k];
      run[k] = __expf(dg[d]) * run[k] + loc;
    }
  }
}

__device__ __forceinline__ void hgrn_out_item(const HgIO& io, int item, char* lds) {
  const int tid = threadIdx.x, lane = tid & 63, l31 = lane & 31, hi = lane >> 5; const int wid = __builtin_amdgcn_readfirstlane(tid >> 6);
  const int bh = item / HG_NG, g = item % HG_NG, b = bh >> 2, h = bh & 3;
  const int tb = wid >> 2, vb = wid & 3;
  float lbv[16];
#pragma unroll
  for (int i = 0; i < 16; ++i) lbv[i] = io.lb_l[h * 128 + 16 * wid + i];
  float dgl[16];
#pragma unroll
  for (int i = 0; i < 16; ++i) dgl[i] = 0.f;
  f32x16 S[2];
  {
    const float* src = io.SLOC + ((size_t)(bh * HG_NG + g) * 8 + wid) * 2048;
    unsigned short* st = (unsigned short*)(lds + L_ST);
#pragma unroll
    for (int blk = 0; blk < 2; ++blk)
#pragma unroll
      for (int r = 0; r < 16; ++r) {
        const float v = src[(blk * 16 + r) * 64 + lane];
        S[blk][r] = v;
        st[(vb * 32 + crow(r, hi)) * (RS / 2) + (2 * (wid >> 2) + blk) * 32 + l31] = (unsigned short)f2bf(v);
      }
  }
  for (int c = 0; c < HG_NS; ++c) {
    const size_t rowc = (size_t)b * SEQ + (size_t)(g * HG_NS + c) * 64;
    chunk_prep<true>(io, lds, rowc + lane, h, wid, lane, lbv, dgl);
    __syncthreads();
    f32x16 oacc = f32x16{};
#pragma unroll
    for (int ks = 0; ks < 8; ++ks) {
      const bf16x8 a = ldsfrag(lds + L_QD, tb * 32 + l31, RS, ks * 32 + hi * 16);
      const bf16x8 bb = ldsfrag(lds + L_ST, vb * 32 + l31, RS, ks * 32 + hi * 16);
      oacc = HG_MFMA(a, bb, oacc);
    }
    f32x16 u[2];
    u_blocks(lds, wid, l31, hi, u);
    if (wid < 3) {
      const int tb2 = (wid > 0) ? 1 : 0, sb2 = (wid == 2) ? 1 : 0;
      f32x16 a_acc = f32x16{};
#pragma unroll
      for (int ks = 0; ks < 8; ++ks) {
        const bf16x8 a = ldsfrag(lds + L_QR, tb2 * 32 + l31, RS, ks * 32 + hi * 16);
        const bf16x8 bb = ldsfrag(lds + L_KR, sb2 * 32 + l31, RS, ks * 32 + hi * 16);
        a_acc = HG_MFMA(a, bb, a_acc);
      }
      unsigned short* al = (unsigned short*)(lds + L_A);
#pragma unroll
      for (int r = 0; r < 16; ++r) {
        const int t = tb2 * 32 + crow(r, hi), s = sb2 * 32 + l31;
        al[t * (TS / 2) + s] = (unsigned short)f2bf((s <= t) ? a_acc[r] : 0.f);
      }
    }
    __syncthreads();
    for (int sb = 0; sb <= tb; ++sb) {
#pragma unroll
      for (int ks = 0; ks < 2; ++ks) {
        const bf16x8 a = ldsfrag(lds + L_A, tb * 32 + l31, TS, sb * 64 + ks * 32 + hi * 16);
        const bf16x8 bb = ldsfrag(lds + L_VT, vb * 32 + l31, TS, sb * 64 + ks * 32 + hi * 16);
        oacc = HG_MFMA(a, bb, oacc);
      }
    }
    {
      const float* blp = (const float*)(lds + L_BL);
      unsigned short* st = (unsigned short*)(lds + L_ST);
#pragma unroll
      for (int blk = 0; blk < 2; ++blk) {
        const int db = 2 * (wid >> 2) + blk;
        const float dec = __expf(blp[db * 32 + l31]);
#pragma unroll
        for (int r = 0; r < 16; ++r) {
          const float v = dec * S[blk][r] + u[blk][r];
          S[blk][r] = v;
          st[(vb * 32 + crow(r, hi)) * (RS / 2) + db * 32 + l31] = (unsigned short)f2bf(v);
        }
      }
      unsigned short* os = (unsigned short*)(lds + L_OST);
#pragma unroll
      for (int r = 0; r < 16; ++r) os[(tb * 32 + crow(r, hi)) * (RS / 2) + vb * 32 + l31] = (unsigned short)f2bf(oacc[r]);
    }
    __syncthreads();
    {
      const int t = tid >> 3, vc = tid & 7;
      const uint4 o0 = *(const uint4*)(lds + L_OST + t * RS + vc * 32), o1 = *(const uint4*)(lds + L_OST + t * RS + vc * 32 + 16);
      const unsigned ow[8] = {o0.x, o0.y, o0.z, o0.w, o1.x, o1.y, o1.z, o1.w};
      float ov[16]; float ss = 0.f;
#pragma unroll
      for (int k = 0; k < 8; ++k) { ov[2 * k] = __uint_as_float(ow[k] << 16); ov[2 * k + 1] = __uint_as_float(ow[k] & 0xffff0000u); ss += ov[2 * k] * ov[2 * k] + ov[2 * k + 1] * ov[2 * k + 1]; }
      ss += __shfl_xor(ss, 1); ss += __shfl_xor(ss, 2); ss += __shfl_xor(ss, 4);
      const float rstd = rsqrtf(ss * (1.0f / 128.0f) + RMS_EPS);
      const bf16* pr = io.P + (rowc + t) * PP;
      const uint4 g0 = *(const uint4*)(pr + C_HGO + h * 128 + vc * 16), g1 = *(const uint4*)(pr + C_HGO + h * 128 + vc * 16 + 8);
      const uint4 z0 = *(const uint4*)(pr + C_HZ + h * 128 + vc * 16), z1 = *(const uint4*)(pr + C_HZ + h * 128 + vc * 16 + 8);
      const unsigned gw[8] = {g0.x, g0.y, g0.z, g0.w, g1.x, g1.y, g1.z, g1.w};
      const unsigned zw[8] = {z0.x, z0.y, z0.z, z0.w, z1.x, z1.y, z1.z, z1.w};
      unsigned yw[8];
#pragma unroll
      for (int k = 0; k < 8; ++k) {
        const float ga = __uint_as_float(gw[k] << 16), gb = __uint_as_float(gw[k] & 0xffff0000u);
        const float za = __uint_as_float(zw[k] << 16), zb = __uint_as_float(zw[k] & 0xffff0000u);
        const float ya = ov[2 * k] * rstd * io.onorm_g[vc * 16 + 2 * k] * fast_sigmoid(ga) * za * fast_sigmoid(za);
        const float yb = ov[2 * k + 1] * rstd * io.onorm_g[vc * 16 + 2 * k + 1] * fast_sigmoid(gb) * zb * fast_sigmoid(zb);
        yw[k] = pk2(ya, yb);
      }
      uint4* yd = (uint4*)(io.Y + (rowc + t) * D_MODEL + h * 128 + vc * 16);
      yd[0] = make_uint4(yw[0], yw[1], yw[2], yw[3]); yd[1] = make_uint4(yw[4], yw[5], yw[6], yw[7]);
    }
  }
  __syncthreads();
}
#undef HG_MFMA
}
namespace cp {
using bf16x8 = __attribute__((ext_vector_type(8))) short;
using f32x16 = __attribute__((ext_vector_type(16))) float;
constexpr int TROWS = 528;
constexpr int BS = 144;
constexpr int HS = 272;
constexpr int L_TK = 0, L_BT = L_TK + TROWS * 128, L_HD = L_BT + 2 * 128 * BS, L_OS = L_HD + 32 * HS, L_END = L_OS + 32 * 64 * 4;
__device__ __forceinline__ int crow(int r, int hi) { return (r & 3) + 8 * (r >> 2) + 4 * hi; }
struct CmpIO {
  const bf16* P; const bf16* W1T;
  const bf16* W2T;
  const float* BIAS1;
  const float* kg0;
  bf16* KC; bf16* VC;
};
__device__ __forceinline__ void cmp_item(const CmpIO& io, int item, char* lds) {
  const int tid = threadIdx.x, lane = tid & 63, l31 = lane & 31, hi = lane >> 5; const int wid = __builtin_amdgcn_readfirstlane(tid >> 6);
  const int rb = item & 7, kv = (item >> 3) & 1, bg = item >> 4, b = bg >> 1, g = bg & 1;
  const int c0 = 32 * rb, tok0 = 16 * c0;
  const bf16* src = io.P + (size_t)b * SEQ * PP + (kv == 0 ? C_KCM : C_VCM) + g * 64;
  for (int q = tid; q < TROWS * 8; q += 512) {
    const int row = q >> 3, ch = q & 7;
    int tok = tok0 + row; if (tok > SEQ - 1) tok = SEQ - 1;
    const uint4 v = *(const uint4*)(src + (size_t)tok * PP + ch * 8);
    *(uint4*)(lds + L_TK + row * 128 + ((ch ^ ((row >> 4) & 7)) << 4)) = v;
  }
  const bf16* w1 = io.W1T + (size_t)kv * 128 * 2048;
  const int n0 = tid >> 3, chq = tid & 7;
  uint4 st0 = *(const uint4*)(w1 + (size_t)n0 * 2048 + chq * 8), st1 = *(const uint4*)(w1 + (size_t)(n0 + 64) * 2048 + chq * 8);
  *(uint4*)(lds + L_BT + n0 * BS + chq * 16) = st0; *(uint4*)(lds + L_BT + (n0 + 64) * BS + chq * 16) = st1;
  __syncthreads();
  const int nb = wid & 3, kh = wid >> 2;
  f32x16 acc = f32x16{};
  for (int l = 0; l < 32; ++l) {
    const int cur = l & 1;
    if (l + 1 < 32) { st0 = *(const uint4*)(w1 + (size_t)n0 * 2048 + (l + 1) * 64 + chq * 8); st1 = *(const uint4*)(w1 + (size_t)(n0 + 64) * 2048 + (l + 1) * 64 + chq * 8); }
#pragma unroll
    for (int kk = 0; kk < 2; ++kk) {
      const int k16 = 2 * kh + kk;
      const int row = 16 * l31 + l;
      const bf16x8 a = *(const bf16x8*)(lds + L_TK + row * 128 + (((k16 * 2 + hi) ^ ((row >> 4) & 7)) << 4));
      const bf16x8 bb = *(const bf16x8*)(lds + L_BT + cur * 128 * BS + (nb * 32 + l31) * BS + k16 * 32 + hi * 16);
      acc = __builtin_amdgcn_mfma_f32_32x32x16_bf16(a, bb, acc, 0, 0, 0);
    }
    if (l + 1 < 32) { *(uint4*)(lds + L_BT + (cur ^ 1) * 128 * BS + n0 * BS + chq * 16) = st0; *(uint4*)(lds + L_BT + (cur ^ 1) * 128 * BS + (n0 + 64) * BS + chq * 16) = st1; }
    __syncthreads();
  }
  float* red = (float*)(lds + L_BT);
  if (kh == 1) {
#pragma unroll
    for (int r = 0; r < 16; ++r) red[(nb * 16 + r) * 64 + lane] = acc[r];
  }
  __syncthreads();
  if (kh == 0) {
    const float bias = io.BIAS1[kv * 128 + nb * 32 + l31];
    unsigned short* hd = (unsigned short*)(lds + L_HD);
#pragma unroll
    for (int r = 0; r < 16; ++r) {
      const float x = acc[r] + red[(nb * 16 + r) * 64 + lane] + bias;
      hd[crow(r, hi) * (HS / 2) + nb * 32 + l31] = (unsigned short)f2bf(x * fast_sigmoid(x));
    }
  }
  __syncthreads();
  if (wid < 2) {
    const bf16* w2 = io.W2T + (size_t)kv * 64 * 128;
    f32x16 o = f32x16{};
#pragma unroll
    for (int ks = 0; ks < 8; ++ks) {
      const bf16x8 a = *(const bf16x8*)(lds + L_HD + l31 * HS + ks * 32 + hi * 16);
      const bf16x8 bb = *(const bf16x8*)(w2 + (size_t)(wid * 32 + l31) * 128 + ks * 16 + hi * 8);
      o = __builtin_amdgcn_mfma_f32_32x32x16_bf16(a, bb, o, 0, 0, 0);
    }
    float* os = (float*)(lds + L_OS);
#pragma unroll
    for (int r = 0; r < 16; ++r) os[crow(r, hi) * 64 + wid * 32 + l31] = o[r];
  }
  __syncthreads();
  {
    const int c = tid >> 4, j4 = (tid & 15) * 4;
    const float4 v = *(const float4*)(lds + L_OS + (c * 64 + j4) * 4);
    float ss = v.x * v.x + v.y * v.y + v.z * v.z + v.w * v.w;
    ss += __shfl_xor(ss, 1); ss += __shfl_xor(ss, 2); ss += __shfl_xor(ss, 4); ss += __shfl_xor(ss, 8);
    float o0 = v.x, o1 = v.y, o2 = v.z, o3 = v.w;
    if (kv == 0) { const float r = rsqrtf(ss * (1.0f / 64.0f) + RMS_EPS); o0 *= r * io.kg0[j4]; o1 *= r * io.kg0[j4 + 1]; o2 *= r * io.kg0[j4 + 2]; o3 *= r * io.kg0[j4 + 3]; }
    if (c0 + c >= NC) { o0 = 0.f; o1 = 0.f; o2 = 0.f; o3 = 0.f; }
    bf16* dst = (kv == 0 ? io.KC : io.VC) + ((size_t)bg * 256 + c0 + c) * 64 + j4;
    *(uint2*)dst = make_uint2(pk2(o0, o1), pk2(o2, o3));
  }
  __syncthreads();
}
}
__global__ void __launch_bounds__(256) k_nsa_prep(bf16* __restrict__ P, const float* __restrict__ qg, const float* __restrict__ kg,
                                                 const float* __restrict__ ropec, const float* __restrict__ ropes) {
    int i = blockIdx.x * blockDim.x + threadIdx.x;
    if (i >= MROWS * 12) return;
    const int row = i / 12, u = i % 12, t = row % SEQ;
    bf16* src; const float* g;
    if (u < 8) { src = P + (size_t)row * PP + C_NQ + u * DH; g = qg; }
    else if (u < 10) { src = P + (size_t)row * PP + C_KSL + (u - 8) * DH; g = kg + 1 * DH; }
    else { src = P + (size_t)row * PP + C_KWN + (u - 10) * DH; g = kg + 2 * DH; }
    uint4 raw[8];
    float ss = 0.f;
#pragma unroll
    for (int c = 0; c < 8; ++c) {
        raw[c] = ((const uint4*)src)[c];
        const unsigned w[4] = {raw[c].x, raw[c].y, raw[c].z, raw[c].w};
#pragma unroll
        for (int k = 0; k < 4; ++k) { const float a = __uint_as_float(w[k] << 16), b = __uint_as_float(w[k] & 0xffff0000u); ss += a * a + b * b; }
    }
    float r = rsqrtf(ss * (1.0f / DH) + RMS_EPS);
    if (u < 8) { r *= 0.125f * 1.4426950408889634f; ((uint4*)src)[0] = raw[0]; }
    float v01[16];
#pragma unroll
    for (int c = 0; c < 8; ++c) {
        const unsigned w[4] = {raw[c].x, raw[c].y, raw[c].z, raw[c].w};
        float v[8];
#pragma unroll
        for (int k = 0; k < 4; ++k) { v[2 * k] = __uint_as_float(w[k] << 16) * r * g[c * 8 + 2 * k]; v[2 * k + 1] = __uint_as_float(w[k] & 0xffff0000u) * r * g[c * 8 + 2 * k + 1]; }
        uint4 o; o.x = pk2(v[0], v[1]); o.y = pk2(v[2], v[3]); o.z = pk2(v[4], v[5]); o.w = pk2(v[6], v[7]);
        if (c < 2 && u >= 8) {
#pragma unroll
            for (int k = 0; k < 8; ++k) v01[c * 8 + k] = v[k];
        } else {
            ((uint4*)src)[c] = o;
        }
    }
    if (u < 8) return;
    float ro[16];
#pragma unroll
    for (int j = 0; j < 8; ++j) {
        const float cs = ropec[t * 8 + j], sn = ropes[t * 8 + j];
        ro[j] = v01[j] * cs - v01[j + 8] * sn;
        ro[j + 8] = v01[j] * sn + v01[j + 8] * cs;
    }
    uint4 o0, o1;
    o0.x = pk2(ro[0], ro[1]); o0.y = pk2(ro[2], ro[3]); o0.z = pk2(ro[4], ro[5]); o0.w = pk2(ro[6], ro[7]);
    o1.x = pk2(ro[8], ro[9]); o1.y = pk2(ro[10], ro[11]); o1.z = pk2(ro[12], ro[13]); o1.w = pk2(ro[14], ro[15]);
    uint4* dst = (uint4*)src;
    dst[0] = o0; dst[1] = o1;
}

__global__ void __launch_bounds__(64) k_hgrn_scan(const bf16* __restrict__ Pb, const float* __restrict__ lb_l, float* __restrict__ o_raw) {
    int hv = blockIdx.x, hd = hv >> 7, lane = threadIdx.x;
    int c0 = hd * HG_DK + lane, c1 = c0 + 64;
    float lb0 = lb_l[c0], lb1 = lb_l[c1];
    float S0 = 0.f, S1 = 0.f;
    for (int t = 0; t < SEQ; ++t) {
        const bf16* pr = Pb + (size_t)t * PP;
        float fl0 = bf2f(pr[C_HF + c0]), fl1 = bf2f(pr[C_HF + c1]);
        float q0 = bf2f(pr[C_HQ + c0]), q1 = bf2f(pr[C_HQ + c1]);
        float v = bf2f(pr[C_HI + hv]);
        float f0 = lb0 + (1.f - lb0) * sigmoidf_(fl0), f1 = lb1 + (1.f - lb1) * sigmoidf_(fl1);
        float k0 = (1.f - lb0) * sigmoidf_(-fl0), k1 = (1.f - lb1) * sigmoidf_(-fl1);
        S0 = f0 * S0 + k0 * v;
        S1 = f1 * S1 + k1 * v;
        float part = q0 * S0 + q1 * S1;
        for (int o = 32; o > 0; o >>= 1) part += __shfl_xor(part, o);
        if (lane == 0) o_raw[(size_t)t * HG_W + hv] = part;
    }
}
__global__ void __launch_bounds__(512) k_hgrn_out(const float* __restrict__ o_raw, const bf16* __restrict__ Pb, const float* __restrict__ onorm_g, bf16* __restrict__ Yb) {
    __shared__ float red[8];
    int t = blockIdx.x, c = threadIdx.x;
    float v = o_raw[(size_t)t * HG_W + c];
    float ss = v * v;
    for (int o = 32; o > 0; o >>= 1) ss += __shfl_xor(ss, o);
    if ((c & 63) == 0) red[c >> 6] = ss;
    __syncthreads();
    int hd = c >> 7;
    float tot = red[hd * 2] + red[hd * 2 + 1];
    float r = rsqrtf(tot / (float)HG_DV + RMS_EPS);
    const bf16* pr = Pb + (size_t)t * PP;
    float o = v * r * onorm_g[c & 127];
    Yb[(size_t)t * D_MODEL + c] = (bf16)f2bf(o * sigmoidf_(bf2f(pr[C_HGO + c])) * siluf_(bf2f(pr[C_HZ + c])));
}
__global__ void k_cmp_hidden(const bf16* __restrict__ Pb, const float* __restrict__ pe, const float* __restrict__ w1, float* __restrict__ hid) {
    int i = blockIdx.x * blockDim.x + threadIdx.x;
    if (i >= 2 * KVH * NC * CMP_HIDDEN) return;
    int n = i % CMP_HIDDEN, c = (i / CMP_HIDDEN) % NC, g = (i / (CMP_HIDDEN * NC)) % KVH, kv = i / (CMP_HIDDEN * NC * KVH);
    int col = (kv == 0 ? C_KCM : C_VCM) + g * DH;
    const float* pek = pe + (size_t)kv * CMP_BLOCK * DH;
    const float* w = w1 + (size_t)kv * CMP_BLOCK * DH * CMP_HIDDEN;
    float acc = 0.f;
    for (int l = 0; l < CMP_BLOCK; ++l) {
        const bf16* pr = Pb + (size_t)(c * CMP_STRIDE + l) * PP + col;
        for (int j = 0; j < DH; ++j) acc = fmaf(bf2f(pr[j]) + pek[l * DH + j], w[(size_t)(l * DH + j) * CMP_HIDDEN + n], acc);
    }
    hid[i] = siluf_(acc);
}
__global__ void k_cmp_out(const float* __restrict__ hid, const float* __restrict__ w2, const float* __restrict__ kg0, float* __restrict__ kvc, bf16* __restrict__ KCb, bf16* __restrict__ VCb) {
    int i = blockIdx.x * blockDim.x + threadIdx.x;
    if (i >= 2 * KVH * NC) return;
    int kv = i / (KVH * NC);
    const float* hrow = hid + (size_t)i * CMP_HIDDEN;
    const float* w = w2 + (size_t)kv * CMP_HIDDEN * DH;
    float out[DH];
#pragma unroll
    for (int j = 0; j < DH; ++j) out[j] = 0.f;
    for (int n = 0; n < CMP_HIDDEN; ++n) {
        float hv = hrow[n];
#pragma unroll
        for (int j = 0; j < DH; ++j) out[j] = fmaf(hv, w[n * DH + j], out[j]);
    }
    float r = 1.f;
    if (kv == 0) {
        float ss = 0.f;
#pragma unroll
        for (int j = 0; j < DH; ++j) ss += out[j] * out[j];
        r = rsqrtf(ss / (float)DH + RMS_EPS);
    }
    const int g_ = (i / NC) % KVH, cc_ = i % NC;
    bf16* dst = (kv == 0 ? KCb : VCb) + ((size_t)g_ * 256 + cc_) * DH;
#pragma unroll
    for (int j = 0; j < DH; ++j) { const float v = (kv == 0) ? out[j] * r * kg0[j] : out[j]; kvc[(size_t)i * DH + j] = v; dst[j] = (bf16)f2bf(v); }
}
__global__ void k_cmp_consts(bf16* __restrict__ OV, bf16* __restrict__ KC, bf16* __restrict__ VC) {
    int i = blockIdx.x * blockDim.x + threadIdx.x;
    if (i < 256 * 64) {
        const int c = i >> 6, j = i & 63;
        float v = 0.f;
        if (c < NC) { const int j0 = (16 * c) >> 6, j1 = (16 * c + 31) >> 6; if (j0 == j1) v = (j == j0) ? 1.f : 0.f; else v = (j == j0 || j == j1) ? 0.5f : 0.f; }
        OV[i] = (bf16)f2bf(v);
    }
    if (i < BATCH * KVH * 64) { const int bg = i >> 6, j = i & 63; KC[((size_t)bg * 256 + 255) * 64 + j] = 0; VC[((size_t)bg * 256 + 255) * 64 + j] = 0; }
}
constexpr int ATT_LDS = 149504 + 256;
template <int MODE>
__global__ void __launch_bounds__(512, 2) k_attn(att::AttnIO io) {
    extern __shared__ __attribute__((aligned(16))) unsigned char lds[];
    const int c = blockIdx.x, bk = c >> 5, s = c & 31;
    att::attn_unit<MODE, 8>(bk >> 1, bk & 1, 63 - s, io, (char*)lds);
    att::attn_unit<MODE, 8>(bk >> 1, bk & 1, s, io, (char*)lds);
}
constexpr int HG_LDS = hg::L_END;
__global__ void __launch_bounds__(512, 2) k_hgrn_state(hg::HgIO io) {
    extern __shared__ __attribute__((aligned(16))) unsigned char lds[];
    hg::hgrn_state_item(io, blockIdx.x, (char*)lds);
}
__global__ void __launch_bounds__(512, 2) k_hgrn_scan2(hg::HgIO io) { hg::hgrn_scan_item(io, blockIdx.x); }
__global__ void __launch_bounds__(512, 2) k_hgrn_out2(hg::HgIO io) {
    extern __shared__ __attribute__((aligned(16))) unsigned char lds[];
    hg::hgrn_out_item(io, blockIdx.x, (char*)lds);
}
constexpr int CMP_LDS = cp::L_END;
__global__ void __launch_bounds__(512, 2) k_cmp_mfma(cp::CmpIO io) {
    extern __shared__ __attribute__((aligned(16))) unsigned char lds[];
    cp::cmp_item(io, blockIdx.x, (char*)lds);
}
__global__ void k_cmp_bias(const float* __restrict__ pe, const float* __restrict__ w1, float* __restrict__ bias1) {
    const int i = threadIdx.x, kv = i >> 7, n = i & 127;
    const float* pk = pe + (size_t)kv * 2048; const float* w = w1 + (size_t)kv * 2048 * 128;
    float acc = 0.f;
    for (int k = 0; k < 2048; ++k) acc = fmaf(pk[k], w[(size_t)k * 128 + n], acc);
    bias1[i] = acc;
}
extern "C" void kernel_launch(void* const* d_in, const int* in_sizes, int n_in, void* d_out, int out_size, void* d_ws, size_t ws_size, hipStream_t stream) {
    const float* x = (const float*)d_in[0];
    const float* p = (const float*)d_in[1];
    const float* norm_g = (const float*)d_in[2];
    const float* w_in = (const float*)d_in[3];
    const float* hgrn_lb = (const float*)d_in[4];
    const float* hgrn_onorm_g = (const float*)d_in[5];
    const float* nsa_qnorm_g = (const float*)d_in[6];
    const float* nsa_knorm_g = (const float*)d_in[7];
    const float* cmp_pe = (const float*)d_in[8];
    const float* cmp_w1 = (const float*)d_in[9];
    const float* cmp_w2 = (const float*)d_in[10];
    const float* w_out = (const float*)d_in[11];
    const float* ple_norm_g = (const float*)d_in[12];
    const float* w_pg = (const float*)d_in[13];
    const float* w_pp = (const float*)d_in[14];
    float* h = (float*)d_out;
    unsigned char* ws = (unsigned char*)d_ws;
    constexpr size_t MiB = 1u << 20;
    bf16* WIN_T = (bf16*)(ws + 1 * MiB);
    bf16* WOUT_T = (bf16*)(ws + 10 * MiB);
    bf16* WPG_T = (bf16*)(ws + 12 * MiB);
    bf16* WPP_T = (bf16*)(ws + 14 * MiB);
    bf16* W1T = (bf16*)(ws + 15 * MiB);
    float* lb_all = (float*)(ws + 16 * MiB);
    float* ropec = lb_all + DEPTH * HG_W;
    float* ropes = ropec + SEQ * 8;
    float* RSA = (float*)(ws + 17 * MiB);
    float* RSB = (float*)(ws + 18 * MiB);
    bf16* BUF[2] = {(bf16*)(ws + 20 * MiB), (bf16*)(ws + 52 * MiB)};
    bf16* PB = (bf16*)(ws + 84 * MiB);
    bf16* T2 = (bf16*)(ws + 92 * MiB);
    bf16* P = (bf16*)(ws + 108 * MiB);
    bf16* PPb = P;
    float* misc = (float*)(ws + 248 * MiB);
    size_t off = 0;
    auto take = [&](size_t n) { float* r = misc + off; off += (n + 63) & ~(size_t)63; return r; };
    float* SLOC = take((size_t)16 * hg::HG_NG * 8 * 2048);
    float* DGL = take((size_t)16 * hg::HG_NG * 128);
    bf16* W2T = (bf16*)take((size_t)2 * 64 * 128 / 2);
    float* BIAS1 = take(256);
    unsigned long long* selmask = (unsigned long long*)take((size_t)BATCH * KVH * SEQ * 2);
    bf16* KC = (bf16*)take((size_t)BATCH * KVH * 256 * 64 / 2);
    bf16* VC = (bf16*)take((size_t)BATCH * KVH * 256 * 64 / 2);
    bf16* OV = (bf16*)take((size_t)256 * 64 / 2);
    if (248 * MiB + off * 4 > ws_size) { fprintf(stderr, "workspace too small: need %zu have %zu\n", 248 * MiB + off * 4, ws_size); return; }

    static bool attr_set = false;
    if (!attr_set) {
        (void)hipFuncSetAttribute((const void*)k_gemm_phase, hipFuncAttributeMaxDynamicSharedMemorySize, GEMM_LDS);
        (void)hipFuncSetAttribute((const void*)k_cmp_mfma, hipFuncAttributeMaxDynamicSharedMemorySize, CMP_LDS);
        (void)hipFuncSetAttribute((const void*)k_hgrn_state, hipFuncAttributeMaxDynamicSharedMemorySize, HG_LDS);
        (void)hipFuncSetAttribute((const void*)k_hgrn_out2, hipFuncAttributeMaxDynamicSharedMemorySize, HG_LDS);
        (void)hipFuncSetAttribute((const void*)k_attn<0>, hipFuncAttributeMaxDynamicSharedMemorySize, ATT_LDS);
        (void)hipFuncSetAttribute((const void*)k_attn<1>, hipFuncAttributeMaxDynamicSharedMemorySize, ATT_LDS);
        (void)hipFuncSetAttribute((const void*)k_attn<2>, hipFuncAttributeMaxDynamicSharedMemorySize, ATT_LDS);
        attr_set = true;
    }

    k_prep_x<<<MROWS / 4, 256, 0, stream>>>(x, h, BUF[0], RSB);
    k_tables<<<(SEQ * 8 + 255) / 256, 256, 0, stream>>>(hgrn_lb, lb_all, ropec, ropes);
    k_cmp_consts<<<64, 256, 0, stream>>>(OV, KC, VC);
    (void)hipMemsetAsync(WIN_T + (size_t)SRC_NGATE_END * D_MODEL, 0, (size_t)104 * D_MODEL * 2, stream);
    (void)hipMemsetAsync(WIN_T + (size_t)4480 * D_MODEL, 0, (size_t)128 * D_MODEL * 2, stream);

    int cur = 0;
    for (int i = 0; i < DEPTH; ++i) {
        k_transpose_w<<<512, 256, 0, stream>>>(w_in + (size_t)i * D_MODEL * IN_COLS, D_MODEL, IN_COLS, WIN_T, norm_g + i * D_MODEL, 1);
        k_transpose_w<<<256, 256, 0, stream>>>(w_out + (size_t)i * D_MODEL * D_MODEL, D_MODEL, D_MODEL, WOUT_T, nullptr, 0);
        k_transpose_w<<<256, 256, 0, stream>>>(w_pg + (size_t)i * D_MODEL * D_MODEL, D_MODEL, D_MODEL, WPG_T, ple_norm_g + i * D_MODEL, 0);
        k_transpose_w<<<128, 256, 0, stream>>>(w_pp + (size_t)i * PLE * D_MODEL, PLE, D_MODEL, WPP_T, nullptr, 0);
        k_f32_to_bf16<<<(MROWS * PLE / 4 + 255) / 256, 256, 0, stream>>>(p + (size_t)i * MROWS * PLE, PB, MROWS * PLE / 4);
        for (int kv = 0; kv < 2; ++kv) {
            k_transpose_w<<<128, 256, 0, stream>>>(cmp_w1 + (size_t)(i * 2 + kv) * 2048 * 128, 2048, 128, W1T + (size_t)kv * 128 * 2048, nullptr, 0);
            k_transpose_w<<<4, 256, 0, stream>>>(cmp_w2 + (size_t)(i * 2 + kv) * 128 * 64, 128, 64, W2T + (size_t)kv * 64 * 128, nullptr, 0);
        }
        k_cmp_bias<<<1, 256, 0, stream>>>(cmp_pe + (size_t)i * 2 * 2048, cmp_w1 + (size_t)i * 2 * 2048 * 128, BIAS1);
        bf16* HB = BUF[cur];
        bf16* Y = BUF[cur ^ 1];
        { GemmArgs a{}; a.A = HB; a.Bt = WIN_T; a.M = MROWS; a.N = NPROJ; a.K = D_MODEL; a.mode = 0; a.O16 = P; a.RSi = RSB;
          k_gemm_phase<<<256, 512, GEMM_LDS, stream>>>(a); }
        k_nsa_prep<<<(MROWS * 12 + 255) / 256, 256, 0, stream>>>(P, nsa_qnorm_g + i * DH, nsa_knorm_g + (size_t)i * 3 * DH, ropec, ropes);
        { cp::CmpIO cio{}; cio.P = P; cio.W1T = W1T; cio.W2T = W2T; cio.BIAS1 = BIAS1; cio.kg0 = nsa_knorm_g + (size_t)i * 3 * DH; cio.KC = KC; cio.VC = VC;
          k_cmp_mfma<<<128, 512, CMP_LDS, stream>>>(cio); }
        { hg::HgIO hio{}; hio.P = P; hio.Y = Y; hio.lb_l = lb_all + i * HG_W; hio.onorm_g = hgrn_onorm_g + i * HG_DV; hio.SLOC = SLOC; hio.DGL = DGL;
          k_hgrn_state<<<256, 512, HG_LDS, stream>>>(hio);
          k_hgrn_scan2<<<128, 512, 0, stream>>>(hio);
          k_hgrn_out2<<<256, 512, HG_LDS, stream>>>(hio); }
        att::AttnIO io{}; io.P = P; io.KC = KC; io.VC = VC; io.Y = Y; io.T2 = T2; io.selmask = selmask; io.ropec = ropec; io.ropes = ropes; io.pass = 0;
        k_attn<2><<<256, 512, ATT_LDS, stream>>>(io);
        { att::AttnIO io1 = io; io1.VC = OV; io1.pass = 1; k_attn<2><<<256, 512, ATT_LDS, stream>>>(io1); }
        k_attn<1><<<256, 512, ATT_LDS, stream>>>(io);
        k_attn<0><<<256, 512, ATT_LDS, stream>>>(io);
        { GemmArgs a{}; a.A = PB; a.Bt = WPP_T; a.M = MROWS; a.N = D_MODEL; a.K = PLE; a.mode = 1; a.O16 = PPb;
          k_gemm_phase<<<256, 512, GEMM_LDS, stream>>>(a); }
        { GemmArgs a{}; a.A = Y; a.Bt = WOUT_T; a.M = MROWS; a.N = D_MODEL; a.K = D_MODEL; a.mode = 2; a.O16 = HB; a.H = h; a.RSo = RSA;
          k_gemm_phase<<<256, 512, GEMM_LDS, stream>>>(a); }
        { GemmArgs a{}; a.A = HB; a.Bt = WPG_T; a.M = MROWS; a.N = D_MODEL; a.K = D_MODEL; a.mode = 3; a.O16 = (i + 1 < DEPTH) ? Y : nullptr; a.H = h; a.RSi = RSA;
          a.RSo = (i + 1 < DEPTH) ? RSB : nullptr; a.PPb = PPb;
          k_gemm_phase<<<256, 512, GEMM_LDS, stream>>>(a); }
        cur ^= 1;
    }
}
```

Measured before the change: 4.071 ms.

## Fuse all per-layer kernels into one persistent megakernel with XCD-aware grid barriers

Replaces the sequence of roughly twenty launches per layer (weight transposes, projection GEMM, NSA prep, compression MLP, HGRN2 state/scan/out, attention passes, output and PLE GEMMs) with a single persistent kernel of 256 workgroups, one per CU. The phases are separated by a hierarchical barrier built from global atomics, first within each XCD and then across XCDs, with a spin timeout. The goal is to remove launch overhead and the tail idle time between dependent kernels. The costs are a single shared LDS budget and register pressure across all phases, barrier spin latency, and a hard requirement of exactly 256 CUs with one resident block each. It also adds opaque threadIdx and zero-initialisation helpers to steer register allocation.

```diff
diff --git a/kernel.hip b/kernel.hip
--- a/kernel.hip
+++ b/kernel.hip
@@ -19,6 +19,9 @@
 
 typedef unsigned short bf16;
 #define LAS __attribute__((address_space(3)))
+__device__ __forceinline__ int opq_tid() { int t = threadIdx.x; asm volatile("" : "+v"(t)); return t; }
+typedef float f32x16_g __attribute__((ext_vector_type(16)));
+__device__ __forceinline__ f32x16_g zero16() { float z; asm volatile("v_mov_b32 %0, 0" : "=v"(z)); f32x16_g r = {z, z, z, z, z, z, z, z, z, z, z, z, z, z, z, z}; return r; }
 __device__ __forceinline__ float bf2f(bf16 v) { return __uint_as_float((unsigned)v << 16); }
 __device__ __forceinline__ unsigned f2bf(float f) { unsigned u = __float_as_uint(f); return (u + 0x7fffu + ((u >> 16) & 1u)) >> 16; }
 __device__ __forceinline__ unsigned pk2(float lo, float hi) { return f2bf(lo) | (f2bf(hi) << 16); }
@@ -57,7 +60,7 @@
 __device__ __forceinline__ unsigned cvt_pk_bf16(float lo, float hi) { unsigned r; asm volatile("v_cvt_pk_bf16_f32 %0, %1, %2" : "=v"(r) : "v"(lo), "v"(hi)); return r; }
 template <class Epi, class Sched, bool ALIGN_EPI = false, bool SP2 = false>
 __device__ __forceinline__ void gemm_phase(PG8_LAS unsigned char* lds, const Gemm g, const Sched& S, const Epi& E) {
-    const int tid = threadIdx.x, wid = __builtin_amdgcn_readfirstlane(tid >> 6), lane = tid & 63, wr = wid >> 2, wc = wid & 3, fr = lane & 15, fq = lane >> 4;
+    const int tid = opq_tid(), wid = __builtin_amdgcn_readfirstlane(tid >> 6), lane = tid & 63, wr = wid >> 2, wc = wid & 3, fr = lane & 15, fq = lane >> 4;
     const int K = g.K, nt = K / BK;
     unsigned voffA[2], voffB[2];
 #pragma unroll
@@ -272,87 +275,6 @@
 };
 }
 
-constexpr int GEMM_LDS = 147456;
-struct GemmArgs { const bf16* A; const bf16* Bt; int M, N, K, mode; bf16* O16; float* H; const float* RSi; float* RSo; const bf16* PPb; };
-
-__global__ void __launch_bounds__(512, 2) k_gemm_phase(GemmArgs a) {
-    extern __shared__ __attribute__((aligned(16))) unsigned char lds[];
-    pg8::Gemm g{a.A, a.Bt, a.M, a.N, a.K};
-    pg8::StaticOrder S; S.init(a.M, a.N, gridDim.x, blockIdx.x);
-    LAS unsigned char* l = (LAS unsigned char*)lds;
-    if (a.mode == 0) { pg8::EpiProj E{a.O16, PP, a.RSi, PP}; pg8::gemm_phase<pg8::EpiProj, pg8::StaticOrder, true, true>(l, g, S, E); }
-    else if (a.mode == 1) { pg8::EpiProj E{a.O16, 1024, nullptr, 1024}; pg8::gemm_phase<pg8::EpiProj, pg8::StaticOrder, true, true>(l, g, S, E); }
-    else if (a.mode == 2) { pg8::EpiHnew E{a.H, a.O16, a.RSo}; pg8::gemm_phase<pg8::EpiHnew, pg8::StaticOrder, true, true>(l, g, S, E); }
-    else { pg8::EpiPle E{a.H, a.O16, a.RSi, a.RSo, a.PPb}; pg8::gemm_phase<pg8::EpiPle, pg8::StaticOrder, true, true>(l, g, S, E); }
-}
-
-__device__ __forceinline__ int map_col(int n, int remap) { return (remap && n >= SRC_NGATE_END) ? n + 104 : n; }
-__global__ void __launch_bounds__(256) k_transpose_w(const float* __restrict__ W, int K, int N, bf16* __restrict__ WT, const float* __restrict__ gk, int remap) {
-    __shared__ float scr_all[4][64 * 33];
-    const int lane = threadIdx.x & 63, wave = threadIdx.x >> 6;
-    float* scr = scr_all[wave];
-    const int nblk = (N + 31) / 32, nitems = (K / 64) * nblk;
-    for (int item = blockIdx.x * 4 + wave; item < nitems; item += gridDim.x * 4) {
-        const int kb = item / nblk, nb = item % nblk, k0 = 64 * kb, n0 = 32 * nb;
-        for (int i = 0; i < 32; ++i) {
-            const int kk = 2 * i + (lane >> 5), n = n0 + (lane & 31);
-            float v = (n < N) ? W[(size_t)(k0 + kk) * N + n] : 0.f;
-            if (gk) v *= gk[k0 + kk];
-            scr[kk * 33 + (lane & 31)] = v;
-        }
-        asm volatile("s_waitcnt lgkmcnt(0)" ::: "memory");
-        const int c = lane & 7;
-        for (int j = 0; j < 4; ++j) {
-            const int nl = (lane >> 3) + 8 * j, n = n0 + nl;
-            if (n < N) {
-                const float* s = scr + (8 * c) * 33 + nl;
-                uint4 o; o.x = pk2(s[0 * 33], s[1 * 33]); o.y = pk2(s[2 * 33], s[3 * 33]); o.z = pk2(s[4 * 33], s[5 * 33]); o.w = pk2(s[6 * 33], s[7 * 33]);
-                *(uint4*)(WT + (size_t)map_col(n, remap) * K + k0 + 8 * c) = o;
-            }
-        }
-        asm volatile("s_waitcnt lgkmcnt(0)" ::: "memory");
-    }
-}
-__global__ void __launch_bounds__(256) k_prep_x(const float* __restrict__ x, float* __restrict__ h, bf16* __restrict__ HB, float* __restrict__ RS) {
-    const int lane = threadIdx.x & 63, row = blockIdx.x * 4 + (threadIdx.x >> 6);
-    const float4* xr = (const float4*)(x + (size_t)row * D_MODEL) + lane;
-    float4* hr = (float4*)(h + (size_t)row * D_MODEL) + lane;
-    uint2* br = (uint2*)(HB + (size_t)row * D_MODEL) + lane;
-    float ss = 0.f;
-#pragma unroll
-    for (int j = 0; j < 4; ++j) {
-        const float4 v = xr[64 * j];
-        hr[64 * j] = v;
-        uint2 w; w.x = pk2(v.x, v.y); w.y = pk2(v.z, v.w); br[64 * j] = w;
-        ss += (v.x * v.x + v.y * v.y) + (v.z * v.z + v.w * v.w);
-    }
-    for (int o = 32; o > 0; o >>= 1) ss += __shfl_xor(ss, o);
-    if (lane < 16) RS[(size_t)row * 16 + lane] = (lane == 0) ? ss : 0.f;
-}
-__global__ void k_f32_to_bf16(const float* __restrict__ src, bf16* __restrict__ dst, int n4) {
-    int i = blockIdx.x * blockDim.x + threadIdx.x;
-    if (i >= n4) return;
-    const float4 v = ((const float4*)src)[i];
-    uint2 w; w.x = pk2(v.x, v.y); w.y = pk2(v.z, v.w);
-    ((uint2*)dst)[i] = w;
-}
-__global__ void k_tables(const float* __restrict__ hgrn_lb, float* __restrict__ lb_all, float* __restrict__ ropec, float* __restrict__ ropes) {
-    int i = blockIdx.x * blockDim.x + threadIdx.x;
-    if (i < HG_W) {
-        float v0 = hgrn_lb[i], v1 = hgrn_lb[HG_W + i], v2 = hgrn_lb[2 * HG_W + i], v3 = hgrn_lb[3 * HG_W + i];
-        float m = fmaxf(fmaxf(v0, v1), fmaxf(v2, v3));
-        v0 = expf(v0 - m); v1 = expf(v1 - m); v2 = expf(v2 - m); v3 = expf(v3 - m);
-        float s = v0 + v1 + v2 + v3;
-        lb_all[i] = 0.f; lb_all[HG_W + i] = v1 / s; lb_all[2 * HG_W + i] = v1 / s + v2 / s; lb_all[3 * HG_W + i] = v1 / s + v2 / s + v3 / s;
-    }
-    if (i < SEQ * 8) {
-        int t = i >> 3, j = i & 7;
-        double inv = pow(500000.0, -(double)(2 * j) / 16.0);
-        double ang = (double)t * inv;
-        ropec[i] = (float)cos(ang);
-        ropes[i] = (float)sin(ang);
-    }
-}
 namespace att {
 using bf16x8 = __attribute__((ext_vector_type(8))) short;
 using s16x4 = __attribute__((ext_vector_type(4))) short;
@@ -440,7 +362,7 @@
 
 template <int MODE, int THRL>
 __device__ __forceinline__ void attn_unit(int b, int kvh, int qb, const AttnIO& io, char* shm) {
-  const int tid = threadIdx.x, lane = tid & 63, r32 = lane & 31, hi = lane >> 5; const int wid = __builtin_amdgcn_readfirstlane(tid >> 6);
+  const int tid = opq_tid(), lane = tid & 63, r32 = lane & 31, hi = lane >> 5; const int wid = __builtin_amdgcn_readfirstlane(tid >> 6);
   const int head = kvh * 4 + (wid >> 1);
   const long rowbase = (long)b * SEQ; const int q0 = qb * 64 + (wid & 1) * 32;
   const int ql = (wid & 1) * 32 + r32;
@@ -488,7 +410,7 @@
   unsigned mlo = 0xffffffffu, mhi_ = 0xffffffffu;
   if (MODE == 0) { const unsigned long long mk = io.selmask[(size_t)(b * KVH + kvh) * SEQ + tq]; mlo = (unsigned)mk; mhi_ = (unsigned)(mk >> 32); }
   int cmaxc = 0; if (MODE == 2) { cmaxc = (tq - 31) >> 4; if (cmaxc < 0) cmaxc = 0; }
-  float mhat = 0.f, l_reg = 0.f; f32x16 o[2]; o[0] = f32x16{}; o[1] = f32x16{}; f32x16 negm = f32x16{}; asm volatile("" : "+v"(negm));
+  float mhat = 0.f, l_reg = 0.f; f32x16 o[2]; o[0] = zero16(); o[1] = zero16(); f32x16 negm = zero16(); asm volatile("" : "+v"(negm));
 #define BMASK(P0, P1, t) do { \
     if (MODE == 0) { if ((t) >= qb) mask_gt(P0, P1, tq - 64 * (t), hi); } \
     else if (MODE == 1) { mask_both(P0, P1, ((t) == 0) ? ql : 1000, ((t) > qb) ? 1000 : ql + 64 * (t) - 512, hi); } \
@@ -752,7 +674,7 @@
 #pragma unroll
   for (int blk = 0; blk < 2; ++blk) {
     const int db = 2 * (wid >> 2) + blk;
-    f32x16 acc = f32x16{};
+    f32x16 acc = zero16();
 #pragma unroll
     for (int ks = 0; ks < 4; ++ks) {
       const bf16x8 a = ldsfrag(lds + L_VT, vb * 32 + l31, TS, ks * 32 + hi * 16);
@@ -764,7 +686,7 @@
 }
 
 __device__ __forceinline__ void hgrn_state_item(const HgIO& io, int item, char* lds) {
-  const int tid = threadIdx.x, lane = tid & 63, l31 = lane & 31, hi = lane >> 5; const int wid = __builtin_amdgcn_readfirstlane(tid >> 6);
+  const int tid = opq_tid(), lane = tid & 63, l31 = lane & 31, hi = lane >> 5; const int wid = __builtin_amdgcn_readfirstlane(tid >> 6);
   const int bh = item / HG_NG, g = item % HG_NG, b = bh >> 2, h = bh & 3;
   float lbv[16];
 #pragma unroll
@@ -772,7 +694,7 @@
   float dgl[16];
 #pragma unroll
   for (int i = 0; i < 16; ++i) dgl[i] = 0.f;
-  f32x16 S[2]; S[0] = f32x16{}; S[1] = f32x16{};
+  f32x16 S[2]; S[0] = zero16(); S[1] = zero16();
   for (int c = 0; c < HG_NS; ++c) {
     const size_t row = (size_t)b * SEQ + (size_t)(g * HG_NS + c) * 64 + lane;
     chunk_prep<false>(io, lds, row, h, wid, lane, lbv, dgl);
@@ -801,7 +723,7 @@
 }
 
 __device__ __forceinline__ void hgrn_scan_item(const HgIO& io, int item) {
-  const int tid = threadIdx.x, bh = item >> 3, w = item & 7;
+  const int tid = opq_tid(), bh = item >> 3, w = item & 7;
   float run[4] = {0.f, 0.f, 0.f, 0.f};
   for (int g = 0; g < HG_NG; ++g) {
     float* p = io.SLOC + ((size_t)(bh * HG_NG + g) * 8 + w) * 2048;
@@ -818,7 +740,7 @@
 }
 
 __device__ __forceinline__ void hgrn_out_item(const HgIO& io, int item, char* lds) {
-  const int tid = threadIdx.x, lane = tid & 63, l31 = lane & 31, hi = lane >> 5; const int wid = __builtin_amdgcn_readfirstlane(tid >> 6);
+  const int tid = opq_tid(), lane = tid & 63, l31 = lane & 31, hi = lane >> 5; const int wid = __builtin_amdgcn_readfirstlane(tid >> 6);
   const int bh = item / HG_NG, g = item % HG_NG, b = bh >> 2, h = bh & 3;
   const int tb = wid >> 2, vb = wid & 3;
   float lbv[16];
@@ -844,7 +766,7 @@
     const size_t rowc = (size_t)b * SEQ + (size_t)(g * HG_NS + c) * 64;
     chunk_prep<true>(io, lds, rowc + lane, h, wid, lane, lbv, dgl);
     __syncthreads();
-    f32x16 oacc = f32x16{};
+    f32x16 oacc = zero16();
 #pragma unroll
     for (int ks = 0; ks < 8; ++ks) {
       const bf16x8 a = ldsfrag(lds + L_QD, tb * 32 + l31, RS, ks * 32 + hi * 16);
@@ -855,7 +777,7 @@
     u_blocks(lds, wid, l31, hi, u);
     if (wid < 3) {
       const int tb2 = (wid > 0) ? 1 : 0, sb2 = (wid == 2) ? 1 : 0;
-      f32x16 a_acc = f32x16{};
+      f32x16 a_acc = zero16();
 #pragma unroll
       for (int ks = 0; ks < 8; ++ks) {
         const bf16x8 a = ldsfrag(lds + L_QR, tb2 * 32 + l31, RS, ks * 32 + hi * 16);
@@ -944,7 +866,7 @@
   bf16* KC; bf16* VC;
 };
 __device__ __forceinline__ void cmp_item(const CmpIO& io, int item, char* lds) {
-  const int tid = threadIdx.x, lane = tid & 63, l31 = lane & 31, hi = lane >> 5; const int wid = __builtin_amdgcn_readfirstlane(tid >> 6);
+  const int tid = opq_tid(), lane = tid & 63, l31 = lane & 31, hi = lane >> 5; const int wid = __builtin_amdgcn_readfirstlane(tid >> 6);
   const int rb = item & 7, kv = (item >> 3) & 1, bg = item >> 4, b = bg >> 1, g = bg & 1;
   const int c0 = 32 * rb, tok0 = 16 * c0;
   const bf16* src = io.P + (size_t)b * SEQ * PP + (kv == 0 ? C_KCM : C_VCM) + g * 64;
@@ -960,7 +882,7 @@
   *(uint4*)(lds + L_BT + n0 * BS + chq * 16) = st0; *(uint4*)(lds + L_BT + (n0 + 64) * BS + chq * 16) = st1;
   __syncthreads();
   const int nb = wid & 3, kh = wid >> 2;
-  f32x16 acc = f32x16{};
+  f32x16 acc = zero16();
   for (int l = 0; l < 32; ++l) {
     const int cur = l & 1;
     if (l + 1 < 32) { st0 = *(const uint4*)(w1 + (size_t)n0 * 2048 + (l + 1) * 64 + chq * 8); st1 = *(const uint4*)(w1 + (size_t)(n0 + 64) * 2048 + (l + 1) * 64 + chq * 8); }
@@ -993,7 +915,7 @@
   __syncthreads();
   if (wid < 2) {
     const bf16* w2 = io.W2T + (size_t)kv * 64 * 128;
-    f32x16 o = f32x16{};
+    f32x16 o = zero16();
 #pragma unroll
     for (int ks = 0; ks < 8; ++ks) {
       const bf16x8 a = *(const bf16x8*)(lds + L_HD + l31 * HS + ks * 32 + hi * 16);
@@ -1019,270 +941,381 @@
   __syncthreads();
 }
 }
-__global__ void __launch_bounds__(256) k_nsa_prep(bf16* __restrict__ P, const float* __restrict__ qg, const float* __restrict__ kg,
-                                                 const float* __restrict__ ropec, const float* __restrict__ ropes) {
-    int i = blockIdx.x * blockDim.x + threadIdx.x;
-    if (i >= MROWS * 12) return;
-    const int row = i / 12, u = i % 12, t = row % SEQ;
-    bf16* src; const float* g;
-    if (u < 8) { src = P + (size_t)row * PP + C_NQ + u * DH; g = qg; }
-    else if (u < 10) { src = P + (size_t)row * PP + C_KSL + (u - 8) * DH; g = kg + 1 * DH; }
-    else { src = P + (size_t)row * PP + C_KWN + (u - 10) * DH; g = kg + 2 * DH; }
-    uint4 raw[8];
-    float ss = 0.f;
-#pragma unroll
-    for (int c = 0; c < 8; ++c) {
-        raw[c] = ((const uint4*)src)[c];
-        const unsigned w[4] = {raw[c].x, raw[c].y, raw[c].z, raw[c].w};
-#pragma unroll
-        for (int k = 0; k < 4; ++k) { const float a = __uint_as_float(w[k] << 16), b = __uint_as_float(w[k] & 0xffff0000u); ss += a * a + b * b; }
-    }
-    float r = rsqrtf(ss * (1.0f / DH) + RMS_EPS);
-    if (u < 8) { r *= 0.125f * 1.4426950408889634f; ((uint4*)src)[0] = raw[0]; }
-    float v01[16];
-#pragma unroll
-    for (int c = 0; c < 8; ++c) {
-        const unsigned w[4] = {raw[c].x, raw[c].y, raw[c].z, raw[c].w};
-        float v[8];
-#pragma unroll
-        for (int k = 0; k < 4; ++k) { v[2 * k] = __uint_as_float(w[k] << 16) * r * g[c * 8 + 2 * k]; v[2 * k + 1] = __uint_as_float(w[k] & 0xffff0000u) * r * g[c * 8 + 2 * k + 1]; }
-        uint4 o; o.x = pk2(v[0], v[1]); o.y = pk2(v[2], v[3]); o.z = pk2(v[4], v[5]); o.w = pk2(v[6], v[7]);
-        if (c < 2 && u >= 8) {
-#pragma unroll
-            for (int k = 0; k < 8; ++k) v01[c * 8 + k] = v[k];
+#define GAS __attribute__((address_space(1)))
+#define XB_TMO      128
+#define XB_XCNT(j)  (256  + 64 * (j))
+#define XB_XSUB(j)  (1280 + 64 * (j))
+#define XB_XGEN(j)  (2304 + 64 * (j))
+#define XB_TOP      3328
+#define XB_TOPGEN   3392
+#define XCD_BAR_WORDS 3456
+#define XB_SPIN_CAP (1u << 18)
+
+__device__ __forceinline__ unsigned xb_ld(unsigned* p)              { return __hip_atomic_load(p, __ATOMIC_RELAXED, __HIP_MEMORY_SCOPE_AGENT); }
+__device__ __forceinline__ unsigned xb_add(unsigned* p, unsigned v) { return __hip_atomic_fetch_add(p, v, __ATOMIC_RELAXED, __HIP_MEMORY_SCOPE_AGENT); }
+__device__ __forceinline__ unsigned xb_xcc_id() { return (unsigned)__builtin_amdgcn_s_getreg((3 << 11) | 20) & 0xFu; }
+#define XB_SPIN(cond, bar) do { unsigned _sp = 0; while (cond) { __builtin_amdgcn_s_sleep(1); \
+    if ((++_sp & 255u) == 0u) { if (xb_ld(&(bar)[XB_TMO])) break; if (_sp > XB_SPIN_CAP) { atomicAdd(&(bar)[XB_TMO], 1u); break; } } } } while (0)
+
+struct XcdBarrier {
+    unsigned* bar; unsigned x;
+    volatile LAS unsigned* st;
+};
+
+__device__ __forceinline__ XcdBarrier xcd_barrier_post(unsigned* bar, volatile LAS unsigned* st) {
+    XcdBarrier b; b.bar = bar; b.x = xb_xcc_id(); b.st = st;
+    if (threadIdx.x == 0) (void)xb_add(&bar[XB_XCNT(b.x)], 1u);
+    return b;
+}
+__device__ __forceinline__ void xcd_barrier_complete(unsigned* bar, unsigned x, unsigned& nloc, unsigned& nx) {
+    const unsigned G = gridDim.x * gridDim.y * gridDim.z;
+    unsigned sum, cnt, mine, sp = 0u;
+    for (;;) {
+        sum = 0u; cnt = 0u; mine = 0u;
+#pragma unroll
+        for (unsigned j = 0; j < 16; ++j) { const unsigned c = xb_ld(&bar[XB_XCNT(j)]); sum += c; cnt += (c > 0u) ? 1u : 0u; mine = (j == x) ? c : mine; }
+        if (sum == G) break;
+        __builtin_amdgcn_s_sleep(1);
+        if ((++sp & 255u) == 0u) { if (xb_ld(&bar[XB_TMO])) break; if (sp > XB_SPIN_CAP) { atomicAdd(&bar[XB_TMO], 1u); break; } }
+    }
+    nloc = mine > 0u ? mine : 1u; nx = cnt > 0u ? cnt : 1u;
+}
+
+__device__ __forceinline__ void xcd_barrier(const XcdBarrier& b) {
+    asm volatile("s_waitcnt vmcnt(0)" ::: "memory");
+    __syncthreads();
+    if (threadIdx.x == 0) {
+        unsigned* bar = b.bar;
+        __builtin_amdgcn_s_waitcnt(0);
+        unsigned nloc = b.st[0], nx = b.st[1];
+        if (nloc == 0u) { xcd_barrier_complete(bar, b.x, nloc, nx); b.st[0] = nloc; b.st[1] = nx; }
+        const unsigned old = xb_add(&bar[XB_XSUB(b.x)], 1u);
+        const unsigned gen = old / nloc;
+        if (old + 1u == (gen + 1u) * nloc) {
+            __builtin_amdgcn_fence(__ATOMIC_RELEASE, "agent");
+            asm volatile("s_waitcnt vmcnt(0)" ::: "memory");
+            const unsigned og = xb_add(&bar[XB_TOP], 1u);
+            const unsigned tg = og / nx;
+            if (og + 1u == (tg + 1u) * nx) xb_add(&bar[XB_TOPGEN], 1u);
+            else XB_SPIN(xb_ld(&bar[XB_TOPGEN]) == tg, bar);
+            __builtin_amdgcn_fence(__ATOMIC_ACQUIRE, "agent");
+            xb_add(&bar[XB_XGEN(b.x)], 1u);
+            asm volatile("s_waitcnt vmcnt(0)" ::: "memory");
         } else {
-            ((uint4*)src)[c] = o;
-        }
-    }
-    if (u < 8) return;
-    float ro[16];
-#pragma unroll
-    for (int j = 0; j < 8; ++j) {
-        const float cs = ropec[t * 8 + j], sn = ropes[t * 8 + j];
-        ro[j] = v01[j] * cs - v01[j + 8] * sn;
-        ro[j + 8] = v01[j] * sn + v01[j + 8] * cs;
-    }
-    uint4 o0, o1;
-    o0.x = pk2(ro[0], ro[1]); o0.y = pk2(ro[2], ro[3]); o0.z = pk2(ro[4], ro[5]); o0.w = pk2(ro[6], ro[7]);
-    o1.x = pk2(ro[8], ro[9]); o1.y = pk2(ro[10], ro[11]); o1.z = pk2(ro[12], ro[13]); o1.w = pk2(ro[14], ro[15]);
-    uint4* dst = (uint4*)src;
-    dst[0] = o0; dst[1] = o1;
-}
-
-__global__ void __launch_bounds__(64) k_hgrn_scan(const bf16* __restrict__ Pb, const float* __restrict__ lb_l, float* __restrict__ o_raw) {
-    int hv = blockIdx.x, hd = hv >> 7, lane = threadIdx.x;
-    int c0 = hd * HG_DK + lane, c1 = c0 + 64;
-    float lb0 = lb_l[c0], lb1 = lb_l[c1];
-    float S0 = 0.f, S1 = 0.f;
-    for (int t = 0; t < SEQ; ++t) {
-        const bf16* pr = Pb + (size_t)t * PP;
-        float fl0 = bf2f(pr[C_HF + c0]), fl1 = bf2f(pr[C_HF + c1]);
-        float q0 = bf2f(pr[C_HQ + c0]), q1 = bf2f(pr[C_HQ + c1]);
-        float v = bf2f(pr[C_HI + hv]);
-        float f0 = lb0 + (1.f - lb0) * sigmoidf_(fl0), f1 = lb1 + (1.f - lb1) * sigmoidf_(fl1);
-        float k0 = (1.f - lb0) * sigmoidf_(-fl0), k1 = (1.f - lb1) * sigmoidf_(-fl1);
-        S0 = f0 * S0 + k0 * v;
-        S1 = f1 * S1 + k1 * v;
-        float part = q0 * S0 + q1 * S1;
-        for (int o = 32; o > 0; o >>= 1) part += __shfl_xor(part, o);
-        if (lane == 0) o_raw[(size_t)t * HG_W + hv] = part;
-    }
-}
-__global__ void __launch_bounds__(512) k_hgrn_out(const float* __restrict__ o_raw, const bf16* __restrict__ Pb, const float* __restrict__ onorm_g, bf16* __restrict__ Yb) {
-    __shared__ float red[8];
-    int t = blockIdx.x, c = threadIdx.x;
-    float v = o_raw[(size_t)t * HG_W + c];
-    float ss = v * v;
-    for (int o = 32; o > 0; o >>= 1) ss += __shfl_xor(ss, o);
-    if ((c & 63) == 0) red[c >> 6] = ss;
+            XB_SPIN(xb_ld(&bar[XB_XGEN(b.x)]) == gen, bar);
+            __builtin_amdgcn_fence(__ATOMIC_ACQUIRE, "agent");
+            asm volatile("s_waitcnt vmcnt(0)" ::: "memory");
+        }
+    }
     __syncthreads();
-    int hd = c >> 7;
-    float tot = red[hd * 2] + red[hd * 2 + 1];
-    float r = rsqrtf(tot / (float)HG_DV + RMS_EPS);
-    const bf16* pr = Pb + (size_t)t * PP;
-    float o = v * r * onorm_g[c & 127];
-    Yb[(size_t)t * D_MODEL + c] = (bf16)f2bf(o * sigmoidf_(bf2f(pr[C_HGO + c])) * siluf_(bf2f(pr[C_HZ + c])));
-}
-__global__ void k_cmp_hidden(const bf16* __restrict__ Pb, const float* __restrict__ pe, const float* __restrict__ w1, float* __restrict__ hid) {
-    int i = blockIdx.x * blockDim.x + threadIdx.x;
-    if (i >= 2 * KVH * NC * CMP_HIDDEN) return;
-    int n = i % CMP_HIDDEN, c = (i / CMP_HIDDEN) % NC, g = (i / (CMP_HIDDEN * NC)) % KVH, kv = i / (CMP_HIDDEN * NC * KVH);
-    int col = (kv == 0 ? C_KCM : C_VCM) + g * DH;
-    const float* pek = pe + (size_t)kv * CMP_BLOCK * DH;
-    const float* w = w1 + (size_t)kv * CMP_BLOCK * DH * CMP_HIDDEN;
-    float acc = 0.f;
-    for (int l = 0; l < CMP_BLOCK; ++l) {
-        const bf16* pr = Pb + (size_t)(c * CMP_STRIDE + l) * PP + col;
-        for (int j = 0; j < DH; ++j) acc = fmaf(bf2f(pr[j]) + pek[l * DH + j], w[(size_t)(l * DH + j) * CMP_HIDDEN + n], acc);
-    }
-    hid[i] = siluf_(acc);
-}
-__global__ void k_cmp_out(const float* __restrict__ hid, const float* __restrict__ w2, const float* __restrict__ kg0, float* __restrict__ kvc, bf16* __restrict__ KCb, bf16* __restrict__ VCb) {
-    int i = blockIdx.x * blockDim.x + threadIdx.x;
-    if (i >= 2 * KVH * NC) return;
-    int kv = i / (KVH * NC);
-    const float* hrow = hid + (size_t)i * CMP_HIDDEN;
-    const float* w = w2 + (size_t)kv * CMP_HIDDEN * DH;
-    float out[DH];
-#pragma unroll
-    for (int j = 0; j < DH; ++j) out[j] = 0.f;
-    for (int n = 0; n < CMP_HIDDEN; ++n) {
-        float hv = hrow[n];
-#pragma unroll
-        for (int j = 0; j < DH; ++j) out[j] = fmaf(hv, w[n * DH + j], out[j]);
-    }
-    float r = 1.f;
-    if (kv == 0) {
+}
+__device__ __forceinline__ int map_col(int n, int remap) { return (remap && n >= SRC_NGATE_END) ? n + 104 : n; }
+__device__ __forceinline__ void dev_transpose_w(const float* __restrict__ W, int K, int N, bf16* __restrict__ WT, const float* __restrict__ gk, int remap,
+                                                float* scr, int gw, int ngw, int lane) {
+    const int nblk = (N + 31) / 32, nitems = (K / 64) * nblk;
+    for (int item = gw; item < nitems; item += ngw) {
+        const int kb = item / nblk, nb = item % nblk, k0 = 64 * kb, n0 = 32 * nb;
+        for (int i = 0; i < 32; ++i) {
+            const int kk = 2 * i + (lane >> 5), n = n0 + (lane & 31);
+            float v = (n < N) ? W[(size_t)(k0 + kk) * N + n] : 0.f;
+            if (gk) v *= gk[k0 + kk];
+            scr[kk * 33 + (lane & 31)] = v;
+        }
+        asm volatile("s_waitcnt lgkmcnt(0)" ::: "memory");
+        const int c = lane & 7;
+        for (int j = 0; j < 4; ++j) {
+            const int nl = (lane >> 3) + 8 * j, n = n0 + nl;
+            if (n < N) {
+                const float* s = scr + (8 * c) * 33 + nl;
+                uint4 o; o.x = pk2(s[0 * 33], s[1 * 33]); o.y = pk2(s[2 * 33], s[3 * 33]); o.z = pk2(s[4 * 33], s[5 * 33]); o.w = pk2(s[6 * 33], s[7 * 33]);
+                *(uint4*)(WT + (size_t)map_col(n, remap) * K + k0 + 8 * c) = o;
+            }
+        }
+        asm volatile("s_waitcnt lgkmcnt(0)" ::: "memory");
+    }
+}
+__device__ __forceinline__ void dev_prep_x(const float* __restrict__ x, float* __restrict__ h, bf16* __restrict__ HB, float* __restrict__ RS, int gw, int ngw, int lane) {
+    for (int row = gw; row < MROWS; row += ngw) {
+        const float4* xr = (const float4*)(x + (size_t)row * D_MODEL) + lane;
+        float4* hr = (float4*)(h + (size_t)row * D_MODEL) + lane;
+        uint2* br = (uint2*)(HB + (size_t)row * D_MODEL) + lane;
         float ss = 0.f;
 #pragma unroll
-        for (int j = 0; j < DH; ++j) ss += out[j] * out[j];
-        r = rsqrtf(ss / (float)DH + RMS_EPS);
-    }
-    const int g_ = (i / NC) % KVH, cc_ = i % NC;
-    bf16* dst = (kv == 0 ? KCb : VCb) + ((size_t)g_ * 256 + cc_) * DH;
-#pragma unroll
-    for (int j = 0; j < DH; ++j) { const float v = (kv == 0) ? out[j] * r * kg0[j] : out[j]; kvc[(size_t)i * DH + j] = v; dst[j] = (bf16)f2bf(v); }
-}
-__global__ void k_cmp_consts(bf16* __restrict__ OV, bf16* __restrict__ KC, bf16* __restrict__ VC) {
-    int i = blockIdx.x * blockDim.x + threadIdx.x;
-    if (i < 256 * 64) {
-        const int c = i >> 6, j = i & 63;
-        float v = 0.f;
-        if (c < NC) { const int j0 = (16 * c) >> 6, j1 = (16 * c + 31) >> 6; if (j0 == j1) v = (j == j0) ? 1.f : 0.f; else v = (j == j0 || j == j1) ? 0.5f : 0.f; }
-        OV[i] = (bf16)f2bf(v);
-    }
-    if (i < BATCH * KVH * 64) { const int bg = i >> 6, j = i & 63; KC[((size_t)bg * 256 + 255) * 64 + j] = 0; VC[((size_t)bg * 256 + 255) * 64 + j] = 0; }
-}
-constexpr int ATT_LDS = 149504 + 256;
-template <int MODE>
-__global__ void __launch_bounds__(512, 2) k_attn(att::AttnIO io) {
+        for (int j = 0; j < 4; ++j) {
+            const float4 v = xr[64 * j];
+            hr[64 * j] = v;
+            uint2 w; w.x = pk2(v.x, v.y); w.y = pk2(v.z, v.w); br[64 * j] = w;
+            ss += (v.x * v.x + v.y * v.y) + (v.z * v.z + v.w * v.w);
+        }
+        for (int o = 32; o > 0; o >>= 1) ss += __shfl_xor(ss, o);
+        if (lane < 16) RS[(size_t)row * 16 + lane] = (lane == 0) ? ss : 0.f;
+    }
+}
+__device__ __forceinline__ void dev_f32_to_bf16(const float* __restrict__ src, bf16* __restrict__ dst, int n4, int gt, int ngt) {
+    for (int i = gt; i < n4; i += ngt) {
+        const float4 v = ((const float4*)src)[i];
+        uint2 w; w.x = pk2(v.x, v.y); w.y = pk2(v.z, v.w);
+        ((uint2*)dst)[i] = w;
+    }
+}
+__device__ __forceinline__ void dev_tables(const float* __restrict__ hgrn_lb, float* __restrict__ lb_all, float* __restrict__ ropec, float* __restrict__ ropes,
+                                           bf16* __restrict__ OV, bf16* __restrict__ KC, bf16* __restrict__ VC, bf16* __restrict__ WIN_T, int gt, int ngt) {
+    for (int i = gt; i < SEQ * 8; i += ngt) {
+        if (i < HG_W) {
+            float v0 = hgrn_lb[i], v1 = hgrn_lb[HG_W + i], v2 = hgrn_lb[2 * HG_W + i], v3 = hgrn_lb[3 * HG_W + i];
+            float m = fmaxf(fmaxf(v0, v1), fmaxf(v2, v3));
+            v0 = expf(v0 - m); v1 = expf(v1 - m); v2 = expf(v2 - m); v3 = expf(v3 - m);
+            float s = v0 + v1 + v2 + v3;
+            lb_all[i] = 0.f; lb_all[HG_W + i] = v1 / s; lb_all[2 * HG_W + i] = v1 / s + v2 / s; lb_all[3 * HG_W + i] = v1 / s + v2 / s + v3 / s;
+        }
+        {
+            int t = i >> 3, j = i & 7;
+            double inv = pow(500000.0, -(double)(2 * j) / 16.0);
+            double ang = (double)t * inv;
+            ropec[i] = (float)cos(ang);
+            ropes[i] = (float)sin(ang);
+        }
+        if (i < 256 * 64) {
+            const int c = i >> 6, j = i & 63;
+            float v = 0.f;
+            if (c < NC) { const int j0 = (16 * c) >> 6, j1 = (16 * c + 31) >> 6; if (j0 == j1) v = (j == j0) ? 1.f : 0.f; else v = (j == j0 || j == j1) ? 0.5f : 0.f; }
+            OV[i] = (bf16)f2bf(v);
+        }
+        if (i < BATCH * KVH * 64) { const int bg = i >> 6, j = i & 63; KC[((size_t)bg * 256 + 255) * 64 + j] = 0; VC[((size_t)bg * 256 + 255) * 64 + j] = 0; }
+    }
+    for (int i = gt; i < 232 * (D_MODEL / 8); i += ngt) {
+        const int r = i / (D_MODEL / 8), c = i % (D_MODEL / 8);
+        const int row = (r < 104) ? SRC_NGATE_END + r : 4480 + (r - 104);
+        *(uint4*)(WIN_T + (size_t)row * D_MODEL + c * 8) = make_uint4(0, 0, 0, 0);
+    }
+}
+__device__ __forceinline__ void dev_cmp_bias(const float* __restrict__ pe, const float* __restrict__ w1, float* __restrict__ bias1, int gw, int ngw, int lane) {
+    for (int o = gw; o < 256; o += ngw) {
+        const int kv = o >> 7, n = o & 127;
+        const float* pk = pe + (size_t)kv * 2048; const float* w = w1 + (size_t)kv * 2048 * 128;
+        float acc = 0.f;
+        for (int k = lane; k < 2048; k += 64) acc = fmaf(pk[k], w[(size_t)k * 128 + n], acc);
+        for (int s = 32; s > 0; s >>= 1) acc += __shfl_xor(acc, s);
+        if (lane == 0) bias1[o] = acc;
+    }
+}
+__device__ __forceinline__ void dev_nsa_prep(bf16* __restrict__ P, const float* __restrict__ qg, const float* __restrict__ kg, const float* __restrict__ ropec,
+                                             const float* __restrict__ ropes, int gt, int ngt) {
+    for (int i = gt; i < MROWS * 12; i += ngt) {
+        const int row = i / 12, u = i % 12, t = row % SEQ;
+        bf16* src; const float* g;
+        if (u < 8) { src = P + (size_t)row * PP + C_NQ + u * DH; g = qg; }
+        else if (u < 10) { src = P + (size_t)row * PP + C_KSL + (u - 8) * DH; g = kg + 1 * DH; }
+        else { src = P + (size_t)row * PP + C_KWN + (u - 10) * DH; g = kg + 2 * DH; }
+        uint4 raw[8];
+        float ss = 0.f;
+#pragma unroll
+        for (int c = 0; c < 8; ++c) {
+            raw[c] = ((const uint4*)src)[c];
+            const unsigned w[4] = {raw[c].x, raw[c].y, raw[c].z, raw[c].w};
+#pragma unroll
+            for (int k = 0; k < 4; ++k) { const float a = __uint_as_float(w[k] << 16), b = __uint_as_float(w[k] & 0xffff0000u); ss += a * a + b * b; }
+        }
+        float r = rsqrtf(ss * (1.0f / DH) + RMS_EPS);
+        if (u < 8) r *= 0.125f * 1.4426950408889634f;
+        float v01[16];
+#pragma unroll
+        for (int c = 0; c < 8; ++c) {
+            const unsigned w[4] = {raw[c].x, raw[c].y, raw[c].z, raw[c].w};
+            float v[8];
+#pragma unroll
+            for (int k = 0; k < 4; ++k) { v[2 * k] = __uint_as_float(w[k] << 16) * r * g[c * 8 + 2 * k]; v[2 * k + 1] = __uint_as_float(w[k] & 0xffff0000u) * r * g[c * 8 + 2 * k + 1]; }
+            uint4 o; o.x = pk2(v[0], v[1]); o.y = pk2(v[2], v[3]); o.z = pk2(v[4], v[5]); o.w = pk2(v[6], v[7]);
+            if (c < 2 && u >= 8) {
+#pragma unroll
+                for (int k = 0; k < 8; ++k) v01[c * 8 + k] = v[k];
+            } else {
+                ((uint4*)src)[c] = o;
+            }
+        }
+        if (u >= 8) {
+            float ro[16];
+#pragma unroll
+            for (int j = 0; j < 8; ++j) {
+                const float cs = ropec[t * 8 + j], sn = ropes[t * 8 + j];
+                ro[j] = v01[j] * cs - v01[j + 8] * sn;
+                ro[j + 8] = v01[j] * sn + v01[j + 8] * cs;
+            }
+            uint4 o0, o1;
+            o0.x = pk2(ro[0], ro[1]); o0.y = pk2(ro[2], ro[3]); o0.z = pk2(ro[4], ro[5]); o0.w = pk2(ro[6], ro[7]);
+            o1.x = pk2(ro[8], ro[9]); o1.y = pk2(ro[10], ro[11]); o1.z = pk2(ro[12], ro[13]); o1.w = pk2(ro[14], ro[15]);
+            ((uint4*)src)[0] = o0; ((uint4*)src)[1] = o1;
+        }
+    }
+}
+
+constexpr int LDS_TOTAL = 153600;
+constexpr int MISC_OFF = 152576;
+static_assert(att::LDS_BYTES <= MISC_OFF && hg::L_END <= MISC_OFF && cp::L_END <= MISC_OFF && pg8::STAGE_BYTES <= MISC_OFF, "LDS map");
+constexpr size_t MiB = 1u << 20;
+constexpr size_t WS_CTL = 0, CTL_ZERO_BYTES = 64 * 1024;
+constexpr size_t WS_WIN = 1 * MiB, WS_WOUT = 10 * MiB, WS_WPG = 12 * MiB, WS_WPP = 14 * MiB, WS_W1T = 15 * MiB, WS_TAB = 16 * MiB, WS_RSA = 17 * MiB, WS_RSB = 18 * MiB,
+                 WS_SMALL = 19 * MiB, WS_BUF0 = 20 * MiB, WS_BUF1 = 52 * MiB, WS_PB = 84 * MiB, WS_T2 = 92 * MiB, WS_P = 108 * MiB, WS_SLOC = 248 * MiB, WS_END = 265 * MiB;
+struct MegaArgs { const float* in[15]; float* out; unsigned char* ws; };
+
+__global__ void __launch_bounds__(512, 2) mega_fwd(MegaArgs a) {
     extern __shared__ __attribute__((aligned(16))) unsigned char lds[];
-    const int c = blockIdx.x, bk = c >> 5, s = c & 31;
-    att::attn_unit<MODE, 8>(bk >> 1, bk & 1, 63 - s, io, (char*)lds);
-    att::attn_unit<MODE, 8>(bk >> 1, bk & 1, s, io, (char*)lds);
-}
-constexpr int HG_LDS = hg::L_END;
-__global__ void __launch_bounds__(512, 2) k_hgrn_state(hg::HgIO io) {
-    extern __shared__ __attribute__((aligned(16))) unsigned char lds[];
-    hg::hgrn_state_item(io, blockIdx.x, (char*)lds);
-}
-__global__ void __launch_bounds__(512, 2) k_hgrn_scan2(hg::HgIO io) { hg::hgrn_scan_item(io, blockIdx.x); }
-__global__ void __launch_bounds__(512, 2) k_hgrn_out2(hg::HgIO io) {
-    extern __shared__ __attribute__((aligned(16))) unsigned char lds[];
-    hg::hgrn_out_item(io, blockIdx.x, (char*)lds);
-}
-constexpr int CMP_LDS = cp::L_END;
-__global__ void __launch_bounds__(512, 2) k_cmp_mfma(cp::CmpIO io) {
-    extern __shared__ __attribute__((aligned(16))) unsigned char lds[];
-    cp::cmp_item(io, blockIdx.x, (char*)lds);
-}
-__global__ void k_cmp_bias(const float* __restrict__ pe, const float* __restrict__ w1, float* __restrict__ bias1) {
-    const int i = threadIdx.x, kv = i >> 7, n = i & 127;
-    const float* pk = pe + (size_t)kv * 2048; const float* w = w1 + (size_t)kv * 2048 * 128;
-    float acc = 0.f;
-    for (int k = 0; k < 2048; ++k) acc = fmaf(pk[k], w[(size_t)k * 128 + n], acc);
-    bias1[i] = acc;
-}
+    const int blk = blockIdx.x, G = gridDim.x;
+    const int ngt = G * 512, ngw = G * 8;
+#define THIN_IDS() const int tid_ = opq_tid(), lane = tid_ & 63, wid_ = __builtin_amdgcn_readfirstlane(tid_ >> 6); const int gt = blk * 512 + tid_, gw = blk * 8 + wid_; \
+    float* scr = (float*)(lds + wid_ * 8448); (void)gt; (void)gw; (void)lane; (void)scr
+    LAS unsigned char* l3 = (LAS unsigned char*)lds;
+    volatile LAS unsigned* MISC = (volatile LAS unsigned*)(l3 + MISC_OFF);
+    if (threadIdx.x < 64) MISC[threadIdx.x] = 0u;
+    __syncthreads();
+    XcdBarrier bar = xcd_barrier_post((unsigned*)(a.ws + WS_CTL) + 1024, MISC + 8);
+#define KARG() ({ const __attribute__((address_space(4))) unsigned long long* k_ = (const __attribute__((address_space(4))) unsigned long long*)__builtin_amdgcn_kernarg_segment_ptr(); asm volatile("" : "+s"(k_)); k_; })
+#define LPTR(k) ((unsigned char*)(GAS unsigned char*)(KARG()[k]))
+#define IN_F(k) ((const float*)LPTR(k))
+#define shm_() ((char*)lds)
+#define WS_PTRS() unsigned char* ws = LPTR(16); \
+    bf16* WIN_T = (bf16*)(ws + WS_WIN); bf16* WOUT_T = (bf16*)(ws + WS_WOUT); bf16* WPG_T = (bf16*)(ws + WS_WPG); bf16* WPP_T = (bf16*)(ws + WS_WPP); \
+    bf16* W1T = (bf16*)(ws + WS_W1T); \
+    float* lb_all = (float*)(ws + WS_TAB); float* ropec = lb_all + DEPTH * HG_W; float* ropes = ropec + SEQ * 8; \
+    float* RSA = (float*)(ws + WS_RSA); float* RSB = (float*)(ws + WS_RSB); \
+    unsigned long long* selmask = (unsigned long long*)(ws + WS_SMALL); \
+    bf16* KC = (bf16*)(ws + WS_SMALL + 256 * 1024); bf16* VC = KC + (size_t)BATCH * KVH * 256 * 64; \
+    bf16* OV = VC + (size_t)BATCH * KVH * 256 * 64; bf16* W2T = OV + 256 * 64; float* BIAS1 = (float*)(W2T + 2 * 64 * 128); float* DGL = BIAS1 + 256; \
+    bf16* BUF0 = (bf16*)(ws + WS_BUF0); bf16* BUF1 = (bf16*)(ws + WS_BUF1); \
+    bf16* PB = (bf16*)(ws + WS_PB); bf16* T2 = (bf16*)(ws + WS_T2); bf16* P = (bf16*)(ws + WS_P); bf16* PPb = P; float* SLOC = (float*)(ws + WS_SLOC); \
+    bf16* HB = (i & 1) ? BUF1 : BUF0; bf16* Y = (i & 1) ? BUF0 : BUF1; float* h = (float*)LPTR(15); \
+    (void)WIN_T; (void)WOUT_T; (void)WPG_T; (void)WPP_T; (void)W1T; (void)lb_all; (void)ropec; (void)ropes; (void)RSA; (void)RSB; (void)selmask; (void)KC; (void)VC; (void)OV; (void)W2T; \
+    (void)BIAS1; (void)DGL; (void)PB; (void)T2; (void)P; (void)PPb; (void)SLOC; (void)HB; (void)Y; (void)h
+
+    {
+    const int i = 0;
+    WS_PTRS();
+    THIN_IDS();
+    const float* x = IN_F(0); const float* norm_g = IN_F(2); const float* w_in = IN_F(3); const float* hgrn_lb = IN_F(4); const float* cmp_pe = IN_F(8);
+    const float* cmp_w1 = IN_F(9); const float* cmp_w2 = IN_F(10);
+    dev_tables(hgrn_lb, lb_all, ropec, ropes, OV, KC, VC, WIN_T, gt, ngt);
+    dev_prep_x(x, h, BUF0, RSB, gw, ngw, lane);
+    dev_transpose_w(w_in, D_MODEL, IN_COLS, WIN_T, norm_g, 1, scr, gw, ngw, lane);
+    for (int kv = 0; kv < 2; ++kv) {
+        dev_transpose_w(cmp_w1 + (size_t)kv * 2048 * 128, 2048, 128, W1T + (size_t)kv * 128 * 2048, nullptr, 0, scr, gw, ngw, lane);
+        dev_transpose_w(cmp_w2 + (size_t)kv * 128 * 64, 128, 64, W2T + (size_t)kv * 64 * 128, nullptr, 0, scr, gw, ngw, lane);
+    }
+    dev_cmp_bias(cmp_pe, cmp_w1, BIAS1, gw, ngw, lane);
+    }
+    xcd_barrier(bar);
+
+    for (int i = 0; i < DEPTH; ++i) {
+        {
+            WS_PTRS();
+            pg8::Gemm g{HB, WIN_T, MROWS, NPROJ, D_MODEL};
+            pg8::StaticOrder S; S.init(MROWS, NPROJ, G, blk);
+            pg8::EpiProj E{P, PP, RSB, PP};
+            pg8::gemm_phase<pg8::EpiProj, pg8::StaticOrder, true, true>(l3, g, S, E);
+        }
+        xcd_barrier(bar);
+        {
+        WS_PTRS();
+        const float* nsa_qnorm_g = IN_F(6); const float* nsa_knorm_g = IN_F(7); const float* hgrn_onorm_g = IN_F(5);
+        { THIN_IDS(); dev_nsa_prep(P, nsa_qnorm_g + i * DH, nsa_knorm_g + (size_t)i * 3 * DH, ropec, ropes, gt, ngt); }
+        {
+            hg::HgIO hio{P, Y, lb_all + i * HG_W, hgrn_onorm_g + i * HG_DV, SLOC, DGL};
+            hg::hgrn_state_item(hio, blk, shm_());
+        }
+        if (blk < 128) {
+            cp::CmpIO cio{P, W1T, W2T, BIAS1, nsa_knorm_g + (size_t)i * 3 * DH, KC, VC};
+            cp::cmp_item(cio, blk, shm_());
+        }
+        {
+        THIN_IDS();
+        const float* p = IN_F(1); const float* norm_g = IN_F(2); const float* w_in = IN_F(3); const float* w_out = IN_F(11); const float* ple_norm_g = IN_F(12);
+        const float* w_pg = IN_F(13); const float* w_pp = IN_F(14);
+        dev_transpose_w(w_out + (size_t)i * D_MODEL * D_MODEL, D_MODEL, D_MODEL, WOUT_T, nullptr, 0, scr, gw, ngw, lane);
+        dev_transpose_w(w_pg + (size_t)i * D_MODEL * D_MODEL, D_MODEL, D_MODEL, WPG_T, ple_norm_g + i * D_MODEL, 0, scr, gw, ngw, lane);
+        dev_transpose_w(w_pp + (size_t)i * PLE * D_MODEL, PLE, D_MODEL, WPP_T, nullptr, 0, scr, gw, ngw, lane);
+        dev_f32_to_bf16(p + (size_t)i * MROWS * PLE, PB, MROWS * PLE / 4, gt, ngt);
+        if (i + 1 < DEPTH) dev_transpose_w(w_in + (size_t)(i + 1) * D_MODEL * IN_COLS, D_MODEL, IN_COLS, WIN_T, norm_g + (i + 1) * D_MODEL, 1, scr, gw, ngw, lane);
+        }
+        }
+        xcd_barrier(bar);
+        {
+            WS_PTRS();
+            const float* hgrn_onorm_g = IN_F(5);
+            hg::HgIO hio{P, Y, lb_all + i * HG_W, hgrn_onorm_g + i * HG_DV, SLOC, DGL};
+            if (blk < 128) hg::hgrn_scan_item(hio, blk);
+            const int bk = blk >> 5, s = blk & 31;
+            att::AttnIO io{P, KC, VC, Y, T2, selmask, ropec, ropes, 0};
+            att::AttnIO io1{P, KC, OV, Y, T2, selmask, ropec, ropes, 1};
+            att::attn_unit<2, 8>(bk >> 1, bk & 1, 63 - s, io, shm_());
+            att::attn_unit<2, 8>(bk >> 1, bk & 1, s, io, shm_());
+            att::attn_unit<2, 8>(bk >> 1, bk & 1, 63 - s, io1, shm_());
+            att::attn_unit<2, 8>(bk >> 1, bk & 1, s, io1, shm_());
+            att::attn_unit<1, 8>(bk >> 1, bk & 1, 63 - s, io, shm_());
+            att::attn_unit<1, 8>(bk >> 1, bk & 1, s, io, shm_());
+            if (i + 1 < DEPTH) {
+                THIN_IDS();
+                const float* cmp_pe = IN_F(8); const float* cmp_w1 = IN_F(9); const float* cmp_w2 = IN_F(10);
+                for (int kv = 0; kv < 2; ++kv) {
+                    dev_transpose_w(cmp_w1 + (size_t)((i + 1) * 2 + kv) * 2048 * 128, 2048, 128, W1T + (size_t)kv * 128 * 2048, nullptr, 0, scr, gw, ngw, lane);
+                    dev_transpose_w(cmp_w2 + (size_t)((i + 1) * 2 + kv) * 128 * 64, 128, 64, W2T + (size_t)kv * 64 * 128, nullptr, 0, scr, gw, ngw, lane);
+                }
+                dev_cmp_bias(cmp_pe + (size_t)(i + 1) * 2 * 2048, cmp_w1 + (size_t)(i + 1) * 2 * 2048 * 128, BIAS1, gw, ngw, lane);
+            }
+        }
+        xcd_barrier(bar);
+        {
+            WS_PTRS();
+            const float* hgrn_onorm_g = IN_F(5);
+            hg::HgIO hio{P, Y, lb_all + i * HG_W, hgrn_onorm_g + i * HG_DV, SLOC, DGL};
+            hg::hgrn_out_item(hio, blk, shm_());
+            const int bk = blk >> 5, s = blk & 31;
+            att::AttnIO io{P, KC, VC, Y, T2, selmask, ropec, ropes, 0};
+            att::attn_unit<0, 8>(bk >> 1, bk & 1, 63 - s, io, shm_());
+            att::attn_unit<0, 8>(bk >> 1, bk & 1, s, io, shm_());
+        }
+        xcd_barrier(bar);
+        {
+            WS_PTRS();
+            pg8::Gemm g{PB, WPP_T, MROWS, D_MODEL, PLE};
+            pg8::StaticOrder S; S.init(MROWS, D_MODEL, G, blk);
+            pg8::EpiProj E{PPb, 1024, nullptr, 1024};
+            pg8::gemm_phase<pg8::EpiProj, pg8::StaticOrder, true, true>(l3, g, S, E);
+        }
+        {
+            WS_PTRS();
+            pg8::Gemm g{Y, WOUT_T, MROWS, D_MODEL, D_MODEL};
+            pg8::StaticOrder S; S.init(MROWS, D_MODEL, G, blk);
+            pg8::EpiHnew E{h, HB, RSA};
+            pg8::gemm_phase<pg8::EpiHnew, pg8::StaticOrder, true, true>(l3, g, S, E);
+        }
+        xcd_barrier(bar);
+        {
+            WS_PTRS();
+            pg8::Gemm g{HB, WPG_T, MROWS, D_MODEL, D_MODEL};
+            pg8::StaticOrder S; S.init(MROWS, D_MODEL, G, blk);
+            pg8::EpiPle E{h, (i + 1 < DEPTH) ? Y : nullptr, RSA, (i + 1 < DEPTH) ? RSB : nullptr, PPb};
+            pg8::gemm_phase<pg8::EpiPle, pg8::StaticOrder, true, true>(l3, g, S, E);
+        }
+        if (i + 1 < DEPTH) xcd_barrier(bar);
+    }
+}
+
 extern "C" void kernel_launch(void* const* d_in, const int* in_sizes, int n_in, void* d_out, int out_size, void* d_ws, size_t ws_size, hipStream_t stream) {
-    const float* x = (const float*)d_in[0];
-    const float* p = (const float*)d_in[1];
-    const float* norm_g = (const float*)d_in[2];
-    const float* w_in = (const float*)d_in[3];
-    const float* hgrn_lb = (const float*)d_in[4];
-    const float* hgrn_onorm_g = (const float*)d_in[5];
-    const float* nsa_qnorm_g = (const float*)d_in[6];
-    const float* nsa_knorm_g = (const float*)d_in[7];
-    const float* cmp_pe = (const float*)d_in[8];
-    const float* cmp_w1 = (const float*)d_in[9];
-    const float* cmp_w2 = (const float*)d_in[10];
-    const float* w_out = (const float*)d_in[11];
-    const float* ple_norm_g = (const float*)d_in[12];
-    const float* w_pg = (const float*)d_in[13];
-    const float* w_pp = (const float*)d_in[14];
-    float* h = (float*)d_out;
-    unsigned char* ws = (unsigned char*)d_ws;
-    constexpr size_t MiB = 1u << 20;
-    bf16* WIN_T = (bf16*)(ws + 1 * MiB);
-    bf16* WOUT_T = (bf16*)(ws + 10 * MiB);
-    bf16* WPG_T = (bf16*)(ws + 12 * MiB);
-    bf16* WPP_T = (bf16*)(ws + 14 * MiB);
-    bf16* W1T = (bf16*)(ws + 15 * MiB);
-    float* lb_all = (float*)(ws + 16 * MiB);
-    float* ropec = lb_all + DEPTH * HG_W;
-    float* ropes = ropec + SEQ * 8;
-    float* RSA = (float*)(ws + 17 * MiB);
-    float* RSB = (float*)(ws + 18 * MiB);
-    bf16* BUF[2] = {(bf16*)(ws + 20 * MiB), (bf16*)(ws + 52 * MiB)};
-    bf16* PB = (bf16*)(ws + 84 * MiB);
-    bf16* T2 = (bf16*)(ws + 92 * MiB);
-    bf16* P = (bf16*)(ws + 108 * MiB);
-    bf16* PPb = P;
-    float* misc = (float*)(ws + 248 * MiB);
-    size_t off = 0;
-    auto take = [&](size_t n) { float* r = misc + off; off += (n + 63) & ~(size_t)63; return r; };
-    float* SLOC = take((size_t)16 * hg::HG_NG * 8 * 2048);
-    float* DGL = take((size_t)16 * hg::HG_NG * 128);
-    bf16* W2T = (bf16*)take((size_t)2 * 64 * 128 / 2);
-    float* BIAS1 = take(256);
-    unsigned long long* selmask = (unsigned long long*)take((size_t)BATCH * KVH * SEQ * 2);
-    bf16* KC = (bf16*)take((size_t)BATCH * KVH * 256 * 64 / 2);
-    bf16* VC = (bf16*)take((size_t)BATCH * KVH * 256 * 64 / 2);
-    bf16* OV = (bf16*)take((size_t)256 * 64 / 2);
-    if (248 * MiB + off * 4 > ws_size) { fprintf(stderr, "workspace too small: need %zu have %zu\n", 248 * MiB + off * 4, ws_size); return; }
-
-    static bool attr_set = false;
-    if (!attr_set) {
-        (void)hipFuncSetAttribute((const void*)k_gemm_phase, hipFuncAttributeMaxDynamicSharedMemorySize, GEMM_LDS);
-        (void)hipFuncSetAttribute((const void*)k_cmp_mfma, hipFuncAttributeMaxDynamicSharedMemorySize, CMP_LDS);
-        (void)hipFuncSetAttribute((const void*)k_hgrn_state, hipFuncAttributeMaxDynamicSharedMemorySize, HG_LDS);
-        (void)hipFuncSetAttribute((const void*)k_hgrn_out2, hipFuncAttributeMaxDynamicSharedMemorySize, HG_LDS);
-        (void)hipFuncSetAttribute((const void*)k_attn<0>, hipFuncAttributeMaxDynamicSharedMemorySize, ATT_LDS);
-        (void)hipFuncSetAttribute((const void*)k_attn<1>, hipFuncAttributeMaxDynamicSharedMemorySize, ATT_LDS);
-        (void)hipFuncSetAttribute((const void*)k_attn<2>, hipFuncAttributeMaxDynamicSharedMemorySize, ATT_LDS);
-        attr_set = true;
-    }
-
-    k_prep_x<<<MROWS / 4, 256, 0, stream>>>(x, h, BUF[0], RSB);
-    k_tables<<<(SEQ * 8 + 255) / 256, 256, 0, stream>>>(hgrn_lb, lb_all, ropec, ropes);
-    k_cmp_consts<<<64, 256, 0, stream>>>(OV, KC, VC);
-    (void)hipMemsetAsync(WIN_T + (size_t)SRC_NGATE_END * D_MODEL, 0, (size_t)104 * D_MODEL * 2, stream);
-    (void)hipMemsetAsync(WIN_T + (size_t)4480 * D_MODEL, 0, (size_t)128 * D_MODEL * 2, stream);
-
-    int cur = 0;
-    for (int i = 0; i < DEPTH; ++i) {
-        k_transpose_w<<<512, 256, 0, stream>>>(w_in + (size_t)i * D_MODEL * IN_COLS, D_MODEL, IN_COLS, WIN_T, norm_g + i * D_MODEL, 1);
-        k_transpose_w<<<256, 256, 0, stream>>>(w_out + (size_t)i * D_MODEL * D_MODEL, D_MODEL, D_MODEL, WOUT_T, nullptr, 0);
-        k_transpose_w<<<256, 256, 0, stream>>>(w_pg + (size_t)i * D_MODEL * D_MODEL, D_MODEL, D_MODEL, WPG_T, ple_norm_g + i * D_MODEL, 0);
-        k_transpose_w<<<128, 256, 0, stream>>>(w_pp + (size_t)i * PLE * D_MODEL, PLE, D_MODEL, WPP_T, nullptr, 0);
-        k_f32_to_bf16<<<(MROWS * PLE / 4 + 255) / 256, 256, 0, stream>>>(p + (size_t)i * MROWS * PLE, PB, MROWS * PLE / 4);
-        for (int kv = 0; kv < 2; ++kv) {
-            k_transpose_w<<<128, 256, 0, stream>>>(cmp_w1 + (size_t)(i * 2 + kv) * 2048 * 128, 2048, 128, W1T + (size_t)kv * 128 * 2048, nullptr, 0);
-            k_transpose_w<<<4, 256, 0, stream>>>(cmp_w2 + (size_t)(i * 2 + kv) * 128 * 64, 128, 64, W2T + (size_t)kv * 64 * 128, nullptr, 0);
-        }
-        k_cmp_bias<<<1, 256, 0, stream>>>(cmp_pe + (size_t)i * 2 * 2048, cmp_w1 + (size_t)i * 2 * 2048 * 128, BIAS1);
-        bf16* HB = BUF[cur];
-        bf16* Y = BUF[cur ^ 1];
-        { GemmArgs a{}; a.A = HB; a.Bt = WIN_T; a.M = MROWS; a.N = NPROJ; a.K = D_MODEL; a.mode = 0; a.O16 = P; a.RSi = RSB;
-          k_gemm_phase<<<256, 512, GEMM_LDS, stream>>>(a); }
-        k_nsa_prep<<<(MROWS * 12 + 255) / 256, 256, 0, stream>>>(P, nsa_qnorm_g + i * DH, nsa_knorm_g + (size_t)i * 3 * DH, ropec, ropes);
-        { cp::CmpIO cio{}; cio.P = P; cio.W1T = W1T; cio.W2T = W2T; cio.BIAS1 = BIAS1; cio.kg0 = nsa_knorm_g + (size_t)i * 3 * DH; cio.KC = KC; cio.VC = VC;
-          k_cmp_mfma<<<128, 512, CMP_LDS, stream>>>(cio); }
-        { hg::HgIO hio{}; hio.P = P; hio.Y = Y; hio.lb_l = lb_all + i * HG_W; hio.onorm_g = hgrn_onorm_g + i * HG_DV; hio.SLOC = SLOC; hio.DGL = DGL;
-          k_hgrn_state<<<256, 512, HG_LDS, stream>>>(hio);
-          k_hgrn_scan2<<<128, 512, 0, stream>>>(hio);
-          k_hgrn_out2<<<256, 512, HG_LDS, stream>>>(hio); }
-        att::AttnIO io{}; io.P = P; io.KC = KC; io.VC = VC; io.Y = Y; io.T2 = T2; io.selmask = selmask; io.ropec = ropec; io.ropes = ropes; io.pass = 0;
-        k_attn<2><<<256, 512, ATT_LDS, stream>>>(io);
-        { att::AttnIO io1 = io; io1.VC = OV; io1.pass = 1; k_attn<2><<<256, 512, ATT_LDS, stream>>>(io1); }
-        k_attn<1><<<256, 512, ATT_LDS, stream>>>(io);
-        k_attn<0><<<256, 512, ATT_LDS, stream>>>(io);
-        { GemmArgs a{}; a.A = PB; a.Bt = WPP_T; a.M = MROWS; a.N = D_MODEL; a.K = PLE; a.mode = 1; a.O16 = PPb;
-          k_gemm_phase<<<256, 512, GEMM_LDS, stream>>>(a); }
-        { GemmArgs a{}; a.A = Y; a.Bt = WOUT_T; a.M = MROWS; a.N = D_MODEL; a.K = D_MODEL; a.mode = 2; a.O16 = HB; a.H = h; a.RSo = RSA;
-          k_gemm_phase<<<256, 512, GEMM_LDS, stream>>>(a); }
-        { GemmArgs a{}; a.A = HB; a.Bt = WPG_T; a.M = MROWS; a.N = D_MODEL; a.K = D_MODEL; a.mode = 3; a.O16 = (i + 1 < DEPTH) ? Y : nullptr; a.H = h; a.RSi = RSA;
-          a.RSo = (i + 1 < DEPTH) ? RSB : nullptr; a.PPb = PPb;
-          k_gemm_phase<<<256, 512, GEMM_LDS, stream>>>(a); }
-        cur ^= 1;
-    }
-}
+    static int grid = 0;
+    if (grid == 0) {
+        if (n_in != 15 || ws_size < WS_END) { fprintf(stderr, "kernel_launch: unexpected inputs / workspace (%d inputs, ws %zu < %zu)\n", n_in, ws_size, (size_t)WS_END); grid = -1; return; }
+        int dev = 0, cus = 0, per_cu = 0;
+        (void)hipGetDevice(&dev);
+        (void)hipDeviceGetAttribute(&cus, hipDeviceAttributeMultiprocessorCount, dev);
+        if (hipFuncSetAttribute((const void*)mega_fwd, hipFuncAttributeMaxDynamicSharedMemorySize, LDS_TOTAL) != hipSuccess) { fprintf(stderr, "kernel_launch: hipFuncSetAttribute failed\n"); grid = -1; return; }
+        (void)hipOccupancyMaxActiveBlocksPerMultiprocessor(&per_cu, (const void*)mega_fwd, 512, LDS_TOTAL);
+        (void)hipGetLastError();
+        if (per_cu < 1 || cus != 256) { fprintf(stderr, "kernel_launch: needs one resident 512-thread workgroup on each of 256 CUs (cus %d, per_cu %d)\n", cus, per_cu); grid = -1; return; }
+        grid = 256;
+    }
+    if (grid < 0) return;
+    (void)hipMemsetAsync((char*)d_ws + WS_CTL, 0, CTL_ZERO_BYTES, stream);
+    MegaArgs a{};
+    for (int i = 0; i < 15; ++i) a.in[i] = (const float*)d_in[i];
+    a.out = (float*)d_out; a.ws = (unsigned char*)d_ws;
+    hipLaunchKernelGGL(mega_fwd, dim3(grid), dim3(512), LDS_TOTAL, stream, a);
+}
```

Result: faster. 3.847 ms (-5.5%).
